# Kernel optimization log

Hardware: AMD Instinct MI355X
Metric: run time of the kernel (lower is better)

The kernel has to match this reference:

```python
"""One inference step of a 1-layer hybrid streaming encoder (Hymba-style parallel head groups).

Layer: h += W_out[ rms(conv group) | rms(attn group) ] over one combined in-projection of rms(h);
       h += squared-ReLU MLP(rms(h)); final RMSNorm.
Conv group: y = B * dwconv3(C * U) (causal, width 3).
Attn group: chunk-causal sliding-window GQA (8 q heads, 2 kv heads, hd 64). A query in chunk c sees
  chunks c-2..c (window 128 = two whole past chunks plus its own chunk) plus the 16 pinned meta-token
  rows. It uses learned per-head sinks and a shared T5 relative-position bias (32 buckets).
16 learned meta tokens are prepended to each new stream (positions 0..15) and dropped from y_prompt.

Inputs:
  x_prompt (BATCH, SEQ, D_MODEL), x_sample (DEC_BATCH, DEC_SEQ, D_MODEL)
  cache_k / cache_v        (DEPTH, DEC_BATCH, min(WINDOW, PAST_LEN), N_KV_HEADS, HEAD_DIM)
  cache_meta_k / _meta_v   (DEPTH, DEC_BATCH, N_META, N_KV_HEADS, HEAD_DIM)
  state_conv               (DEPTH, DEC_BATCH, CONV_W-1, CONV_DIM)   last conv-input rows
  weights (see setup_inputs)
Outputs (tuple):
  y_prompt       (BATCH, SEQ, D_MODEL)
  y_sample       (DEC_BATCH, DEC_SEQ, D_MODEL)
  p_k, p_v       (DEPTH, BATCH, min(WINDOW, SEQ), N_KV_HEADS, HEAD_DIM)   prompt window rows
  p_meta_k, p_meta_v (DEPTH, BATCH, N_META, N_KV_HEADS, HEAD_DIM)       pinned meta rows
  p_conv         (DEPTH, BATCH, CONV_W-1, CONV_DIM)
  s_k, s_v       (DEPTH, DEC_BATCH, DEC_SEQ, N_KV_HEADS, HEAD_DIM)       new rows of the sample
  s_conv         (DEPTH, DEC_BATCH, CONV_W-1, CONV_DIM)
"""
import math
import jax, jax.numpy as jnp
from jax import lax

D_MODEL = 1024
BATCH = 8
SEQ = 8192
DEPTH = 1
DEC_BATCH = 16
DEC_SEQ = 32
PAST_LEN = 4096

CHUNK = 64
N_META = 16
CONV_DIM = D_MODEL // 2
CONV_W = 3
N_HEADS = 8
N_KV_HEADS = 2
HEAD_DIM = 64
GROUP = N_HEADS // N_KV_HEADS
Q_DIM = N_HEADS * HEAD_DIM
KV_DIM = N_KV_HEADS * HEAD_DIM
MIX_DIM = CONV_DIM + Q_DIM
IN_DIM = 3 * CONV_DIM + Q_DIM + 2 * KV_DIM
WINDOW = 128
WIN_CHUNKS = WINDOW // CHUNK
N_BUCKETS = 32
MAX_DISTANCE = 128
D_FF = 4 * D_MODEL
EPS = 1e-6
SPLITS = [CONV_DIM, 2 * CONV_DIM, 3 * CONV_DIM, 3 * CONV_DIM + Q_DIM, 3 * CONV_DIM + Q_DIM + KV_DIM]


def rms_norm(x, g):
    xf = x.astype(jnp.float32)
    y = xf * lax.rsqrt(jnp.mean(xf * xf, axis=-1, keepdims=True) + EPS)
    return (y * g.astype(jnp.float32)).astype(x.dtype)


def t5_bucket(rp):
    nb = N_BUCKETS // 2
    max_exact = nb // 2
    ret = jnp.where(rp > 0, nb, 0)
    n = jnp.abs(rp)
    nf = jnp.maximum(n, 1).astype(jnp.float32)
    large = max_exact + (jnp.log(nf / max_exact) / math.log(MAX_DISTANCE / max_exact) * (nb - max_exact)).astype(jnp.int32)
    large = jnp.minimum(large, nb - 1)
    return ret + jnp.where(n < max_exact, n, large)


def rel_bias(table, q_pos, k_pos):
    b = table[t5_bucket(k_pos - q_pos)]
    b = jnp.moveaxis(b, -1, -3)
    return b.reshape(b.shape[:-3] + (N_KV_HEADS, GROUP) + b.shape[-2:]).astype(jnp.float32)


def sink_attention(q, k, v, bias, sinks, mask=None):
    s = jnp.einsum("...qhgd,...khd->...hgqk", q.astype(jnp.float32), k.astype(jnp.float32)) * (HEAD_DIM ** -0.5) + bias
    if mask is not None:
        s = jnp.where(mask, s, -jnp.inf)
    sink = sinks.astype(jnp.float32).reshape(N_KV_HEADS, GROUP, 1, 1)
    m = jnp.maximum(jnp.max(s, axis=-1, keepdims=True), sink)
    p = jnp.exp(s - m)
    denom = jnp.sum(p, axis=-1, keepdims=True) + jnp.exp(sink - m)
    o = jnp.einsum("...hgqk,...khd->...qhgd", p / denom, v.astype(jnp.float32))
    return o.astype(q.dtype)


def causal_conv(up, w, length):
    y = up[:, 0:length] * w[0]
    for j in range(1, CONV_W):
        y = y + up[:, j:j + length] * w[j]
    return y


def in_projection(xn, w_in):
    return jnp.split(xn @ w_in, SPLITS, axis=-1)


def prompt_mixer(xn, w_in, conv_w, sinks, table):
    bsz, L, _ = xn.shape
    b, c, u, q, k, v = in_projection(xn, w_in)
    uc = c * u
    up = jnp.pad(uc, ((0, 0), (CONV_W - 1, 0), (0, 0)))
    y_conv = b * causal_conv(up, conv_w, L)
    conv_state = uc[:, L - (CONV_W - 1):]
    q = q.reshape(bsz, L, N_KV_HEADS, GROUP, HEAD_DIM)
    k = k.reshape(bsz, L, N_KV_HEADS, HEAD_DIM)
    v = v.reshape(bsz, L, N_KV_HEADS, HEAD_DIM)
    km, vm = k[:, :N_META], v[:, :N_META]
    pm = jnp.arange(N_META, dtype=jnp.int32)
    o_meta = sink_attention(q[:, :N_META], km, vm, rel_bias(table, pm[:, None], pm[None, :]), sinks)
    S = L - N_META
    nc = S // CHUNK
    qf = q[:, N_META:].reshape(bsz, nc, CHUNK, N_KV_HEADS, GROUP, HEAD_DIM)

    def band(t):
        tp = jnp.pad(t, ((0, 0), (WIN_CHUNKS * CHUNK, 0), (0, 0), (0, 0)))
        tp = tp.reshape(bsz, nc + WIN_CHUNKS, CHUNK, N_KV_HEADS, HEAD_DIM)
        return jnp.concatenate([tp[:, j:j + nc] for j in range(WIN_CHUNKS + 1)], axis=2)

    def with_meta(tm, t):
        tmb = jnp.broadcast_to(tm[:, None], (bsz, nc) + tm.shape[1:])
        return jnp.concatenate([tmb, band(t)], axis=2)

    kf = with_meta(km, k[:, N_META:])
    vf = with_meta(vm, v[:, N_META:])
    ci = jnp.arange(nc, dtype=jnp.int32)[:, None, None]
    qi = jnp.arange(CHUNK, dtype=jnp.int32)[None, :, None]
    r = jnp.arange((WIN_CHUNKS + 1) * CHUNK, dtype=jnp.int32)[None, None, :]
    frame_k = ci * CHUNK - WIN_CHUNKS * CHUNK + r
    q_pos = N_META + ci * CHUNK + qi
    k_pos = jnp.concatenate([jnp.broadcast_to(pm[None, None, :], (nc, 1, N_META)), N_META + frame_k], axis=-1)
    valid = jnp.concatenate([jnp.ones((nc, 1, N_META), dtype=bool), frame_k >= 0], axis=-1)
    bias = rel_bias(table, q_pos, k_pos)
    o_f = sink_attention(qf, kf, vf, bias, sinks, valid[:, None, None])
    y_attn = jnp.concatenate([o_meta.reshape(bsz, N_META, Q_DIM), o_f.reshape(bsz, S, Q_DIM)], axis=1)
    n_keep = min(WINDOW, S)
    return y_conv, y_attn, k[:, L - n_keep:], v[:, L - n_keep:], km, vm, conv_state


def sample_mixer(xn, w_in, conv_w, sinks, table, ck, cv, cmk, cmv, conv_state):
    bsz, S, _ = xn.shape
    b, c, u, q, k, v = in_projection(xn, w_in)
    uc = c * u
    up = jnp.concatenate([conv_state.astype(uc.dtype), uc], axis=1)
    y_conv = b * causal_conv(up, conv_w, S)
    new_conv = up[:, S:]
    q = q.reshape(bsz, S, N_KV_HEADS, GROUP, HEAD_DIM)
    k = k.reshape(bsz, S, N_KV_HEADS, HEAD_DIM)
    v = v.reshape(bsz, S, N_KV_HEADS, HEAD_DIM)
    n_win = ck.shape[1]
    k_all = jnp.concatenate([cmk.astype(k.dtype), ck.astype(k.dtype), k], axis=1)
    v_all = jnp.concatenate([cmv.astype(v.dtype), cv.astype(v.dtype), v], axis=1)
    q_pos = N_META + PAST_LEN + jnp.arange(S, dtype=jnp.int32)[:, None]
    k_pos = jnp.concatenate([
        jnp.arange(N_META, dtype=jnp.int32),
        N_META + PAST_LEN - n_win + jnp.arange(n_win, dtype=jnp.int32),
        N_META + PAST_LEN + jnp.arange(S, dtype=jnp.int32)])[None, :]
    o = sink_attention(q, k_all, v_all, rel_bias(table, q_pos, k_pos), sinks)
    return y_conv, o.reshape(bsz, S, Q_DIM), k, v, new_conv


def merge(y_conv, y_attn, g_conv, g_attn, w_out):
    return jnp.concatenate([rms_norm(y_conv, g_conv), rms_norm(y_attn, g_attn)], axis=-1) @ w_out


def sq_relu_mlp(x, w_up, w_down):
    h = jax.nn.relu(x @ w_up)
    return (h * h) @ w_down


def setup_inputs(seed: int = 0) -> dict:
    key = jax.random.key(seed)
    ks = jax.random.split(key, 20)
    n_win = min(WINDOW, PAST_LEN)
    f32 = jnp.float32
    nrm = lambda k, s, sc: jax.random.normal(k, s, f32) * sc
    gain = lambda k, s: 1.0 + 0.02 * jax.random.normal(k, s, f32)
    return {
        "x_prompt": nrm(ks[0], (BATCH, SEQ, D_MODEL), 1.0),
        "x_sample": nrm(ks[1], (DEC_BATCH, DEC_SEQ, D_MODEL), 1.0),
        "cache_k": nrm(ks[2], (DEPTH, DEC_BATCH, n_win, N_KV_HEADS, HEAD_DIM), 1.0),
        "cache_v": nrm(ks[3], (DEPTH, DEC_BATCH, n_win, N_KV_HEADS, HEAD_DIM), 1.0),
        "cache_meta_k": nrm(ks[4], (DEPTH, DEC_BATCH, N_META, N_KV_HEADS, HEAD_DIM), 1.0),
        "cache_meta_v": nrm(ks[5], (DEPTH, DEC_BATCH, N_META, N_KV_HEADS, HEAD_DIM), 1.0),
        "state_conv": nrm(ks[6], (DEPTH, DEC_BATCH, CONV_W - 1, CONV_DIM), 1.0),
        "meta_tokens": nrm(ks[7], (N_META, D_MODEL), 1.0),
        "norm_mix": gain(ks[8], (DEPTH, D_MODEL)),
        "w_in": nrm(ks[9], (DEPTH, D_MODEL, IN_DIM), D_MODEL ** -0.5),
        "conv_w": nrm(ks[10], (DEPTH, CONV_W, CONV_DIM), CONV_W ** -0.5),
        "attn_sinks": nrm(ks[11], (DEPTH, N_HEADS), 0.5),
        "rel_bias_table": nrm(ks[12], (N_BUCKETS, N_HEADS), 0.2),
        "norm_conv_out": gain(ks[13], (DEPTH, CONV_DIM)),
        "norm_attn_out": gain(ks[14], (DEPTH, Q_DIM)),
        "w_out": nrm(ks[15], (DEPTH, MIX_DIM, D_MODEL), MIX_DIM ** -0.5),
        "norm_mlp": gain(ks[16], (DEPTH, D_MODEL)),
        "w_up": nrm(ks[17], (DEPTH, D_MODEL, D_FF), D_MODEL ** -0.5),
        "w_down": nrm(ks[18], (DEPTH, D_FF, D_MODEL), D_FF ** -0.5),
        "norm_final": gain(ks[19], (D_MODEL,)),
    }


def reference(x_prompt, x_sample, cache_k, cache_v, cache_meta_k, cache_meta_v, state_conv, meta_tokens,
              norm_mix, w_in, conv_w, attn_sinks, rel_bias_table, norm_conv_out, norm_attn_out, w_out,
              norm_mlp, w_up, w_down, norm_final):
    bsz = x_prompt.shape[0]
    hp = jnp.concatenate([jnp.broadcast_to(meta_tokens.astype(x_prompt.dtype)[None], (bsz, N_META, D_MODEL)), x_prompt], axis=1)
    hs = x_sample
    pk, pv, pmk, pmv, pc, sk, sv, sc = [], [], [], [], [], [], [], []
    for l in range(DEPTH):
        yc, ya, kw, vw, mk, mv, cs = prompt_mixer(rms_norm(hp, norm_mix[l]), w_in[l], conv_w[l], attn_sinks[l], rel_bias_table)
        hp = hp + merge(yc, ya, norm_conv_out[l], norm_attn_out[l], w_out[l])
        hp = hp + sq_relu_mlp(rms_norm(hp, norm_mlp[l]), w_up[l], w_down[l])
        pk.append(kw); pv.append(vw); pmk.append(mk); pmv.append(mv); pc.append(cs)
        yc, ya, kn, vn, cn = sample_mixer(rms_norm(hs, norm_mix[l]), w_in[l], conv_w[l], attn_sinks[l], rel_bias_table,
                                          cache_k[l], cache_v[l], cache_meta_k[l], cache_meta_v[l], state_conv[l])
        hs = hs + merge(yc, ya, norm_conv_out[l], norm_attn_out[l], w_out[l])
        hs = hs + sq_relu_mlp(rms_norm(hs, norm_mlp[l]), w_up[l], w_down[l])
        sk.append(kn); sv.append(vn); sc.append(cn)
    y_prompt = rms_norm(hp, norm_final)[:, N_META:]
    y_sample = rms_norm(hs, norm_final)
    return (y_prompt, y_sample, jnp.stack(pk), jnp.stack(pv), jnp.stack(pmk), jnp.stack(pmv), jnp.stack(pc),
            jnp.stack(sk), jnp.stack(sv), jnp.stack(sc))
```

## Files before the change

### kernel.hip

```cpp
#include <hip/hip_runtime.h>
#include <cstdio>
#include <cstdint>
namespace pg8 {
#define PG8_LAS __attribute__((address_space(3)))
typedef unsigned short bf16_t;
typedef short bf16x8 __attribute__((ext_vector_type(8)));
typedef float f32x4 __attribute__((ext_vector_type(4)));
typedef unsigned u32x4 __attribute__((ext_vector_type(4)));
constexpr int BM = 256, BK = 64, HALF = 128, HTB = HALF * BK * 2  , STAGE_BYTES = 8 * HTB, NXCD = 8, WGM = 8;

__host__ __device__ __forceinline__ int lds_byte(int r, int c) { const int st = (r >> 4) * 2 + (c >> 5), rr = r & 15, cc = c & 31, ob = rr * 64 + cc * 2; return st * 1024 + (ob ^ (((ob >> 9) & 1) << 5)); }
__host__ __device__ __forceinline__ void stage_rc(int b, int& R, int& C) { const int st = b / 1024, sb = b % 1024, swz = sb ^ (((sb >> 9) & 1) << 5); R = (st >> 1) * 16 + swz / 64; C = (st & 1) * 32 + (swz % 64) / 2; }
__host__ __device__ __forceinline__ int perm32(int rho) { const int n = rho >> 4, i = rho & 15; return 8 * (i >> 2) + 4 * n + (i & 3); }

struct Unit { int pm, pn, kofs, nt, ks; };
struct Gemm { const bf16_t* A; const bf16_t* Bt; int M, N, K; };

struct StaticOrder {
    int nM, nN, nwg, G, c;
    __host__ __device__ __forceinline__ void init(int M, int N, int G_, int c_) { nM = M / BM; nN = N / BM; nwg = nM * nN; G = G_; c = c_; }
    __host__ __device__ __forceinline__ bool next(int i, Unit& u) const {
        const long L = (long)i * G + c; if (L >= nwg) return false;
        int wgid = (int)L; { const int q = nwg / NXCD, r = nwg % NXCD, xcd = wgid % NXCD, off = wgid / NXCD; wgid = (xcd < r ? xcd * (q + 1) : r * (q + 1) + (xcd - r) * q) + off; }
        const int nig = WGM * nN, gid = wgid / nig, fm = gid * WGM, gsz = (nM - fm) < WGM ? (nM - fm) : WGM;
        u.pm = fm + ((wgid % nig) % gsz); u.pn = (wgid % nig) / gsz; return true;
    }
    __device__ __forceinline__ void a_ready(const Unit&) const {}
    __device__ __forceinline__ void done(const Unit&) const {}
};

template <int NMP, int NMS, int N, int K, int KSPLIT>
struct PhaseOrder {
    static constexpr int nN = N / BM, nwg = NMP * nN, ntfull = K / BK, nextra = NMS * nN * KSPLIT;
    int G, c;
    __device__ __forceinline__ void init(int G_, int c_) { G = G_; c = c_; }
    __device__ __forceinline__ Unit get(int i) const {
        const int L = i * G + c; Unit u;
        if (L < nwg) {
            int wgid = L; { constexpr int q = nwg / NXCD, r = nwg % NXCD; const int xcd = wgid % NXCD, off = wgid / NXCD; wgid = (xcd < r ? xcd * (q + 1) : r * (q + 1) + (xcd - r) * q) + off; }
            constexpr int nig = WGM * nN; const int gid = wgid / nig, fm = gid * WGM, gsz = (NMP - fm) < WGM ? (NMP - fm) : WGM;
            u.pm = fm + ((wgid % nig) % gsz); u.pn = (wgid % nig) / gsz; u.kofs = 0; u.nt = ntfull; u.ks = 0;
        } else {
            const int e = L - nwg;
            u.ks = e % KSPLIT; u.pn = (e / KSPLIT) % nN; u.pm = NMP + e / (KSPLIT * nN); u.nt = (e < nextra) ? ntfull / KSPLIT : 0; u.kofs = u.ks * (ntfull / KSPLIT) * BK;
        }
        return u;
    }
    __device__ __forceinline__ void a_ready(const Unit&) const {}
    __device__ __forceinline__ void done(const Unit&) const {}
};
__device__ __forceinline__ unsigned cvt_pk_bf16(float lo, float hi) { unsigned r; asm volatile("v_cvt_pk_bf16_f32 %0, %1, %2" : "=v"(r) : "v"(lo), "v"(hi)); return r; }
typedef unsigned u32x2 __attribute__((ext_vector_type(2)));
constexpr float RMS_EPS = 1e-6f;

struct EpiProj {
    static constexpr bool PERM = true, AFTER_DRAIN = false;
    bf16_t* O; int ldc;
    __device__ __forceinline__ void operator()(const f32x4 (&acc)[2][2][4][2], const Unit& u, int wr, int wc, int fr, int fq) const {
        const int row0 = u.pm * BM + wr * 64 + fr, col0 = u.pn * BM + wc * 32 + 8 * fq;
#pragma unroll
        for (int ai = 0; ai < 2; ++ai)
#pragma unroll
            for (int m = 0; m < 4; ++m) { bf16_t* rowp = O + (size_t)(row0 + ai * HALF + m * 16) * ldc + col0;
#pragma unroll
                for (int bj = 0; bj < 2; ++bj) { const f32x4 v0 = acc[ai][bj][m][0], v1 = acc[ai][bj][m][1];
                    u32x4 w; w.x = cvt_pk_bf16(v0[0], v0[1]); w.y = cvt_pk_bf16(v0[2], v0[3]); w.z = cvt_pk_bf16(v1[0], v1[1]); w.w = cvt_pk_bf16(v1[2], v1[3]);
                    *(u32x4*)(rowp + bj * HALF) = w; } }
    }
};
struct EpiUp {
    static constexpr bool PERM = true, AFTER_DRAIN = false;
    bf16_t* O; int ldc; const float* ssq;
    __device__ __forceinline__ void operator()(const f32x4 (&acc)[2][2][4][2], const Unit& u, int wr, int wc, int fr, int fq) const {
        const int row0 = u.pm * BM + wr * 64 + fr, col0 = u.pn * BM + wc * 32 + 8 * fq;
#pragma unroll
        for (int ai = 0; ai < 2; ++ai)
#pragma unroll
            for (int m = 0; m < 4; ++m) { const int row = row0 + ai * HALF + m * 16; bf16_t* rowp = O + (size_t)row * ldc + col0;
                const f32x4* sp = (const f32x4*)(ssq + (size_t)row * 16); const f32x4 s0 = sp[0], s1 = sp[1], s2 = sp[2], s3 = sp[3];
                const float tot = ((s0[0] + s0[1]) + (s0[2] + s0[3])) + ((s1[0] + s1[1]) + (s1[2] + s1[3])) + ((s2[0] + s2[1]) + (s2[2] + s2[3])) + ((s3[0] + s3[1]) + (s3[2] + s3[3]));
                const float rs = 1.0f / sqrtf(tot * (1.0f / 1024.0f) + RMS_EPS);
#pragma unroll
                for (int bj = 0; bj < 2; ++bj) { f32x4 v0 = acc[ai][bj][m][0] * rs, v1 = acc[ai][bj][m][1] * rs;
#pragma unroll
                    for (int e = 0; e < 4; ++e) { v0[e] = fmaxf(v0[e], 0.f); v0[e] *= v0[e]; v1[e] = fmaxf(v1[e], 0.f); v1[e] *= v1[e]; }
                    u32x4 w; w.x = cvt_pk_bf16(v0[0], v0[1]); w.y = cvt_pk_bf16(v0[2], v0[3]); w.z = cvt_pk_bf16(v1[0], v1[1]); w.w = cvt_pk_bf16(v1[2], v1[3]);
                    *(u32x4*)(rowp + bj * HALF) = w; } }
    }
};
struct EpiOut {
    static constexpr bool PERM = false, AFTER_DRAIN = false;
    const float* xp; const float* xs; float* out; bf16_t* xn; float* ssq; int nprompt;
    __device__ __forceinline__ void operator()(const f32x4 (&acc)[2][2][4][2], const Unit& u, int wr, int wc, int fr, int fq) const {
        const int col0 = u.pn * BM + wc * 32 + 4 * fq;
#pragma unroll
        for (int ai = 0; ai < 2; ++ai)
#pragma unroll
            for (int m = 0; m < 4; ++m) { const int row = u.pm * BM + ai * HALF + wr * 64 + m * 16 + fr;
                const float* base = (row < nprompt) ? xp + (size_t)row * 1024 : xs + (size_t)(row - nprompt) * 1024;
                float q = 0.f;
#pragma unroll
                for (int bj = 0; bj < 2; ++bj)
#pragma unroll
                    for (int n = 0; n < 2; ++n) { const int c = col0 + bj * HALF + n * 16; const f32x4 h = *(const f32x4*)(base + c) + acc[ai][bj][m][n];
                        *(f32x4*)(out + (size_t)row * 1024 + c) = h; u32x2 w; w.x = cvt_pk_bf16(h[0], h[1]); w.y = cvt_pk_bf16(h[2], h[3]); *(u32x2*)(xn + (size_t)row * 1024 + c) = w;
                        q += (h[0] * h[0] + h[1] * h[1]) + (h[2] * h[2] + h[3] * h[3]); }
                q += __shfl_xor(q, 16); q += __shfl_xor(q, 32);
                if (fq == 0) ssq[(size_t)row * 16 + u.pn * 4 + wc] = q; }
    }
};
struct EpiDown {
    static constexpr bool PERM = false, AFTER_DRAIN = false;
    float* out; float* slab; int nMp; int nsrows;
    __device__ __forceinline__ void operator()(const f32x4 (&acc)[2][2][4][2], const Unit& u, int wr, int wc, int fr, int fq) const {
        const int col0 = u.pn * BM + wc * 32 + 4 * fq;
        if (u.pm < nMp) {
#pragma unroll
            for (int ai = 0; ai < 2; ++ai)
#pragma unroll
                for (int m = 0; m < 4; ++m) { const int row = u.pm * BM + ai * HALF + wr * 64 + m * 16 + fr; float* rowp = out + (size_t)row * 1024 + col0;
#pragma unroll
                    for (int bj = 0; bj < 2; ++bj)
#pragma unroll
                        for (int n = 0; n < 2; ++n) { float* p = rowp + bj * HALF + n * 16; *(f32x4*)p = *(const f32x4*)p + acc[ai][bj][m][n]; } }
        } else {
            float* sl = slab + (size_t)u.ks * nsrows * 1024;
#pragma unroll
            for (int ai = 0; ai < 2; ++ai)
#pragma unroll
                for (int m = 0; m < 4; ++m) { const int row = (u.pm - nMp) * BM + ai * HALF + wr * 64 + m * 16 + fr; float* rowp = sl + (size_t)row * 1024 + col0;
#pragma unroll
                    for (int bj = 0; bj < 2; ++bj)
#pragma unroll
                        for (int n = 0; n < 2; ++n) *(f32x4*)(rowp + bj * HALF + n * 16) = acc[ai][bj][m][n]; }
        }
    }
};

template <class Epi, class Sched, bool ALIGN_EPI = false, bool SP2 = false>
__device__ __forceinline__ void gemm_phase(PG8_LAS unsigned char* lds, const Gemm g, const Sched& S, const Epi& E) {
    int tid_l = threadIdx.x; asm volatile("" : "+v"(tid_l));
    const int tid = tid_l, wid = __builtin_amdgcn_readfirstlane(tid >> 6), lane = tid & 63, wr = wid >> 2, wc = wid & 3, fr = lane & 15, fq = lane >> 4;
    const int K = g.K;
    unsigned voffA[2], voffB[2];
#pragma unroll
    for (int i = 0; i < 2; ++i) { int R, C; stage_rc(tid * 16 + i * 8192, R, C); const int Rb = Epi::PERM ? ((R & ~31) + perm32(R & 31)) : R;
        voffA[i] = (unsigned)(R * K + C) * 2u; voffB[i] = (unsigned)(Rb * K + C) * 2u; }
    const size_t kstep = (size_t)(BK * 2);
    const size_t hstep = (size_t)HALF * K * 2;
    const size_t tstep = 2 * hstep;
    const unsigned ldsw = (unsigned)wid * 1024u;
    const int aoff = lds_byte(wr * 64 + fr, fq * 8), boff = lds_byte(wc * 32 + fr, fq * 8);
#define PG8_SA(b, h) (((b) * 2 + (h)) * HTB)
#define PG8_SB(b, h) ((4 + (b) * 2 + (h)) * HTB)
#define PG8_STAGE(bufoff, gbase, voff) do { _Pragma("unroll") for (int _i = 0; _i < 2; ++_i) \
        __builtin_amdgcn_global_load_lds((const unsigned*)((const char*)(gbase) + (voff)[_i]), (PG8_LAS unsigned*)(lds + (bufoff) + ldsw + _i * 8192), 16, 0, 0); } while (0)
#define PG8_LDA(dst, b, h) do { _Pragma("unroll") for (int m = 0; m < 4; ++m) _Pragma("unroll") for (int k = 0; k < 2; ++k) dst[m][k] = *(const PG8_LAS bf16x8*)(lds + PG8_SA(b, h) + aoff + m * 2048 + k * 1024); } while (0)
#define PG8_LDB(dst, b, h) do { _Pragma("unroll") for (int n = 0; n < 2; ++n) _Pragma("unroll") for (int k = 0; k < 2; ++k) dst[n][k] = *(const PG8_LAS bf16x8*)(lds + PG8_SB(b, h) + boff + n * 2048 + k * 1024); } while (0)
#define PG8_MMA(ai, bj, At, Bt) do { __builtin_amdgcn_s_setprio(1); _Pragma("unroll") for (int m = 0; m < 4; ++m) _Pragma("unroll") for (int n = 0; n < 2; ++n) _Pragma("unroll") for (int k = 0; k < 2; ++k) \
        acc[ai][bj][m][n] = __builtin_amdgcn_mfma_f32_16x16x32_bf16(Bt[n][k], At[m][k], acc[ai][bj][m][n], 0, 0, 0); __builtin_amdgcn_s_setprio(0); } while (0)
#define PG8_WAIT_V(n) asm volatile("s_waitcnt vmcnt(" #n ")" ::: "memory")
#define PG8_WAIT_L(n) asm volatile("s_waitcnt lgkmcnt(" #n ")" ::: "memory")
#define PG8_BAR __builtin_amdgcn_s_barrier()
#define PG8_SCHED __builtin_amdgcn_sched_barrier(0)
    Unit cur = S.get(0), nxt; int ui = 0;
    if (cur.nt == 0) return;
    f32x4 acc[2][2][4][2];
#pragma unroll
    for (int a = 0; a < 2; ++a)
#pragma unroll
        for (int b = 0; b < 2; ++b)
#pragma unroll
            for (int m = 0; m < 4; ++m)
#pragma unroll
                for (int n = 0; n < 2; ++n) acc[a][b][m][n] = (f32x4){0.f, 0.f, 0.f, 0.f};
    bf16x8 At[4][2], B0[2][2], B1[2][2];
    const char* cA = (const char*)g.A + (size_t)cur.pm * tstep + (size_t)cur.kofs * 2; const char* cB = (const char*)g.Bt + (size_t)cur.pn * tstep + (size_t)cur.kofs * 2;
    S.a_ready(cur);
    if constexpr (SP2) {
        PG8_STAGE(PG8_SB(0, 0), cB, voffB); PG8_STAGE(PG8_SB(0, 1), cB + hstep, voffB); PG8_STAGE(PG8_SA(0, 0), cA, voffA); PG8_STAGE(PG8_SA(0, 1), cA + hstep, voffA);
        if (wr == 1) PG8_BAR;
        PG8_WAIT_V(2); PG8_BAR;
        PG8_STAGE(PG8_SB(1, 0), cB + kstep, voffB); PG8_STAGE(PG8_SA(1, 0), cA + kstep, voffA); PG8_STAGE(PG8_SB(1, 1), cB + hstep + kstep, voffB);
        PG8_WAIT_V(6); PG8_BAR;
    } else {
        PG8_STAGE(PG8_SB(0, 0), cB, voffB); PG8_STAGE(PG8_SA(0, 0), cA, voffA); PG8_STAGE(PG8_SB(0, 1), cB + hstep, voffB); PG8_STAGE(PG8_SA(0, 1), cA + hstep, voffA);
        if (wr == 1) PG8_BAR;
        PG8_WAIT_V(4); PG8_BAR;
        PG8_STAGE(PG8_SB(1, 0), cB + kstep, voffB); PG8_STAGE(PG8_SA(1, 0), cA + kstep, voffA); PG8_STAGE(PG8_SB(1, 1), cB + hstep + kstep, voffB);
        PG8_WAIT_V(6); PG8_BAR;
    }
    for (;;) {
        nxt = S.get(ui + 1); const bool has_next = nxt.nt != 0;
        const char* nA = has_next ? (const char*)g.A + (size_t)nxt.pm * tstep + (size_t)nxt.kofs * 2 : cA; const char* nB = has_next ? (const char*)g.Bt + (size_t)nxt.pn * tstep + (size_t)nxt.kofs * 2 : cB;
        const int nt = cur.nt;
        for (int t = 0; t < nt; t += 2) {
            const bool last = (t == nt - 2);
            const char* a1 = cA + (size_t)(t + 1) * kstep;
            const char* a2 = last ? nA : cA + (size_t)(t + 2) * kstep; const char* b2 = last ? nB : cB + (size_t)(t + 2) * kstep;
            const char* a3 = a2 + kstep; const char* b3 = b2 + kstep;
            if (last && has_next) S.a_ready(nxt);
            if constexpr (SP2) {
            PG8_LDB(B0, 0, 0); PG8_LDB(B1, 0, 1); PG8_SCHED; PG8_LDA(At, 0, 0); PG8_STAGE(PG8_SA(1, 1), a1 + hstep, voffA);
            PG8_WAIT_V(8); PG8_WAIT_L(0); PG8_BAR; PG8_MMA(0, 0, At, B0); PG8_MMA(0, 1, At, B1); PG8_BAR; PG8_SCHED;
            PG8_LDA(At, 0, 1); PG8_STAGE(PG8_SB(0, 0), b2, voffB); PG8_STAGE(PG8_SB(0, 1), b2 + hstep, voffB); PG8_STAGE(PG8_SA(0, 0), a2, voffA);
            PG8_WAIT_V(8); PG8_WAIT_L(0); PG8_BAR; PG8_MMA(1, 0, At, B0); PG8_MMA(1, 1, At, B1); PG8_BAR; PG8_SCHED;
            PG8_LDB(B0, 1, 0); PG8_LDB(B1, 1, 1); PG8_SCHED; PG8_LDA(At, 1, 0); PG8_STAGE(PG8_SA(0, 1), a2 + hstep, voffA);
            PG8_WAIT_V(8); PG8_WAIT_L(0); PG8_BAR; PG8_MMA(0, 0, At, B0); PG8_MMA(0, 1, At, B1); PG8_BAR; PG8_SCHED;
            PG8_LDA(At, 1, 1); PG8_STAGE(PG8_SB(1, 0), b3, voffB); PG8_STAGE(PG8_SB(1, 1), b3 + hstep, voffB); PG8_STAGE(PG8_SA(1, 0), a3, voffA);
            PG8_WAIT_V(8); PG8_WAIT_L(0); PG8_BAR; PG8_MMA(1, 0, At, B0); PG8_MMA(1, 1, At, B1); PG8_BAR; PG8_SCHED;
            } else {
            PG8_LDB(B0, 0, 0); PG8_SCHED; PG8_LDA(At, 0, 0); PG8_STAGE(PG8_SA(1, 1), a1 + hstep, voffA);
            PG8_WAIT_L(8); PG8_BAR; PG8_WAIT_L(0); PG8_MMA(0, 0, At, B0); PG8_BAR; PG8_SCHED;
            PG8_LDB(B1, 0, 1); PG8_STAGE(PG8_SB(0, 0), b2, voffB);
            PG8_BAR; PG8_WAIT_L(0); PG8_MMA(0, 1, At, B1); PG8_BAR;
            PG8_LDA(At, 0, 1); PG8_STAGE(PG8_SA(0, 0), a2, voffA);
            PG8_BAR; PG8_WAIT_L(0); PG8_MMA(1, 0, At, B0); PG8_BAR; PG8_SCHED;
            PG8_STAGE(PG8_SB(0, 1), b2 + hstep, voffB);
            PG8_WAIT_V(6); PG8_BAR; PG8_MMA(1, 1, At, B1); PG8_BAR;
            PG8_LDB(B0, 1, 0); PG8_SCHED; PG8_LDA(At, 1, 0); PG8_STAGE(PG8_SA(0, 1), a2 + hstep, voffA);
            PG8_WAIT_L(8); PG8_BAR; PG8_WAIT_L(0); PG8_MMA(0, 0, At, B0); PG8_BAR; PG8_SCHED;
            PG8_LDB(B1, 1, 1); PG8_STAGE(PG8_SB(1, 0), b3, voffB);
            PG8_BAR; PG8_WAIT_L(0); PG8_MMA(0, 1, At, B1); PG8_BAR;
            PG8_LDA(At, 1, 1); PG8_STAGE(PG8_SA(1, 0), a3, voffA);
            PG8_BAR; PG8_WAIT_L(0); PG8_MMA(1, 0, At, B0); PG8_BAR; PG8_SCHED;
            PG8_STAGE(PG8_SB(1, 1), b3 + hstep, voffB);
            PG8_WAIT_V(6); PG8_BAR; PG8_MMA(1, 1, At, B1); PG8_BAR;
            }
        }
        if constexpr (ALIGN_EPI) { if (wr == 0) PG8_BAR; }
        if constexpr (!Epi::AFTER_DRAIN) { E(acc, cur, wr, wc, fr, fq); S.done(cur); }
        if (!has_next) break;
#pragma unroll
        for (int a = 0; a < 2; ++a)
#pragma unroll
            for (int b = 0; b < 2; ++b)
#pragma unroll
                for (int m = 0; m < 4; ++m)
#pragma unroll
                    for (int n = 0; n < 2; ++n) acc[a][b][m][n] = (f32x4){0.f, 0.f, 0.f, 0.f};
        cur = nxt; cA = nA; cB = nB; ++ui;
        if constexpr (ALIGN_EPI) { if (wr == 1) PG8_BAR; }
    }
    PG8_WAIT_V(0);
    if constexpr (!ALIGN_EPI) { if (wr == 0) PG8_BAR; }
    PG8_BAR;
    if constexpr (Epi::AFTER_DRAIN) { E.fused(acc, cur, wr, wc, fr, fq, lds, wid, lane); S.done(cur); }
#undef PG8_SA
#undef PG8_SB
#undef PG8_STAGE
#undef PG8_LDA
#undef PG8_LDB
#undef PG8_MMA
#undef PG8_WAIT_V
#undef PG8_WAIT_L
#undef PG8_BAR
#undef PG8_SCHED
}
}

constexpr int D = 1024, NIN = 2304, FF = 4096;
constexpr int NB = 8, SEQ = 8192, NPROMPT = NB * SEQ;
constexpr int SB = 16, SS = 32, NSAMP = SB * SS;
constexpr int MTOT = NPROMPT + NSAMP;
constexpr int NMETA = 16, CONVD = 512, QD = 512, KVD = 128, HD = 64;
constexpr int COL_B = 0, COL_C = 512, COL_U = 1024, COL_Q = 1536, COL_K = 2048, COL_V = 2176;
constexpr float EPS = 1e-6f;
constexpr float LOG2E = 1.4426950408889634f;
constexpr float C2 = 0.125f * LOG2E;
constexpr size_t O_YP = 0, O_YS = 67108864, O_PK = 67633152, O_PV = 67764224, O_PMK = 67895296, O_PMV = 67911680, O_PC = 67928064, O_SK = 67936256, O_SV = 68001792, O_SC = 68067328, O_END = 68083712;
constexpr size_t MiB = 1u << 20;
constexpr size_t WS_CTL = 0, CTL_ZERO_BYTES = 64 * 1024;
constexpr size_t WS_WIN = 2 * MiB, WS_WOUT = 8 * MiB, WS_WUP = 10 * MiB, WS_WDN = 18 * MiB;
constexpr size_t WS_METAPROJ = 26 * MiB;
constexpr size_t WS_METAKV = 26 * MiB + 256 * 1024;
constexpr size_t WS_SSQ = 27 * MiB;
constexpr size_t WS_XN2 = 32 * MiB;
constexpr size_t WS_XN0 = 161 * MiB;
constexpr size_t WS_PROJ = 290 * MiB;
constexpr size_t WS_MIX = 581 * MiB;
constexpr size_t WS_HID = 161 * MiB;
constexpr size_t WS_SLAB = 678 * MiB;
constexpr size_t WS_END = 710 * MiB;
constexpr int DN_KSPLIT = 16;
static_assert(WS_SSQ + (size_t)MTOT * 16 * 4 <= WS_XN2 && WS_XN2 + (size_t)MTOT * D * 2 <= WS_XN0 && WS_XN0 + (size_t)MTOT * D * 2 <= WS_PROJ && WS_PROJ + (size_t)MTOT * NIN * 2 <= WS_MIX && WS_MIX + (size_t)MTOT * D * 2 <= WS_END && WS_HID + (size_t)MTOT * FF * 2 <= WS_END, "ws map");

constexpr int NWAVES = 8, NTHREADS = 512;
constexpr int LDS_BYTES = 147456;
constexpr int LDSCTL_OFF = 131072;

#define LAS __attribute__((address_space(3)))
typedef unsigned short bf16;
typedef unsigned v4u __attribute__((ext_vector_type(4)));
typedef float f32x4 __attribute__((ext_vector_type(4)));

__device__ __forceinline__ unsigned f2bf(float f) { unsigned u = __builtin_bit_cast(unsigned, f); return (u + 0x7fffu + ((u >> 16) & 1u)) >> 16; }
__device__ __forceinline__ unsigned pk2(float lo, float hi) { return f2bf(lo) | (f2bf(hi) << 16); }
__device__ __forceinline__ float bflo(unsigned w) { return __builtin_bit_cast(float, w << 16); }
__device__ __forceinline__ float bfhi(unsigned w) { return __builtin_bit_cast(float, w & 0xffff0000u); }
__device__ __forceinline__ float wave_sum(float v) {
#pragma unroll
    for (int o = 1; o < 64; o <<= 1) v += __shfl_xor(v, o);
    return v;
}

#define XB_TMO      128
#define XB_XCNT(j)  (256  + 64 * (j))
#define XB_XSUB(j)  (1280 + 64 * (j))
#define XB_XGEN(j)  (2304 + 64 * (j))
#define XB_TOP      3328
#define XB_TOPGEN   3392
#define XCD_BAR_WORDS 3456
#define XB_SPIN_CAP (1u << 18)

__device__ __forceinline__ unsigned xb_ld(unsigned* p)              { return __hip_atomic_load(p, __ATOMIC_RELAXED, __HIP_MEMORY_SCOPE_AGENT); }
__device__ __forceinline__ unsigned xb_add(unsigned* p, unsigned v) { return __hip_atomic_fetch_add(p, v, __ATOMIC_RELAXED, __HIP_MEMORY_SCOPE_AGENT); }
__device__ __forceinline__ unsigned xb_xcc_id() { return (unsigned)__builtin_amdgcn_s_getreg((3 << 11) | 20) & 0xFu; }
#define XB_SPIN(cond, bar) do { unsigned _sp = 0; while (cond) { __builtin_amdgcn_s_sleep(1); \
    if ((++_sp & 255u) == 0u) { if (xb_ld(&(bar)[XB_TMO])) break; if (_sp > XB_SPIN_CAP) { atomicAdd(&(bar)[XB_TMO], 1u); break; } } } } while (0)

struct XcdBarrier {
    unsigned* bar; unsigned x;
    volatile LAS unsigned* st;
};

__device__ __forceinline__ XcdBarrier xcd_barrier_post(unsigned* bar, volatile LAS unsigned* st) {
    XcdBarrier b; b.bar = bar; b.x = xb_xcc_id(); b.st = st;
    if (threadIdx.x == 0) (void)xb_add(&bar[XB_XCNT(b.x)], 1u);
    return b;
}
__device__ __forceinline__ void xcd_barrier_complete(unsigned* bar, unsigned x, unsigned& nloc, unsigned& nx) {
    const unsigned G = gridDim.x * gridDim.y * gridDim.z;
    unsigned sum, cnt, mine, sp = 0u;
    for (;;) {
        sum = 0u; cnt = 0u; mine = 0u;
#pragma unroll
        for (unsigned j = 0; j < 16; ++j) { const unsigned c = xb_ld(&bar[XB_XCNT(j)]); sum += c; cnt += (c > 0u) ? 1u : 0u; mine = (j == x) ? c : mine; }
        if (sum == G) break;
        __builtin_amdgcn_s_sleep(1);
        if ((++sp & 255u) == 0u) { if (xb_ld(&bar[XB_TMO])) break; if (sp > XB_SPIN_CAP) { atomicAdd(&bar[XB_TMO], 1u); break; } }
    }
    nloc = mine > 0u ? mine : 1u; nx = cnt > 0u ? cnt : 1u;
}

__device__ __forceinline__ void xcd_barrier(const XcdBarrier& b) {
    asm volatile("s_waitcnt vmcnt(0)" ::: "memory");
    __syncthreads();
    if (threadIdx.x == 0) {
        unsigned* bar = b.bar;
        __builtin_amdgcn_s_waitcnt(0);
        unsigned nloc = b.st[0], nx = b.st[1];
        if (nloc == 0u) { xcd_barrier_complete(bar, b.x, nloc, nx); b.st[0] = nloc; b.st[1] = nx; }
        const unsigned old = xb_add(&bar[XB_XSUB(b.x)], 1u);
        const unsigned gen = old / nloc;
        if (old + 1u == (gen + 1u) * nloc) {
            __builtin_amdgcn_fence(__ATOMIC_RELEASE, "agent");
            asm volatile("s_waitcnt vmcnt(0)" ::: "memory");
            const unsigned og = xb_add(&bar[XB_TOP], 1u);
            const unsigned tg = og / nx;
            if (og + 1u == (tg + 1u) * nx) xb_add(&bar[XB_TOPGEN], 1u);
            else XB_SPIN(xb_ld(&bar[XB_TOPGEN]) == tg, bar);
            __builtin_amdgcn_fence(__ATOMIC_ACQUIRE, "agent");
            xb_add(&bar[XB_XGEN(b.x)], 1u);
            asm volatile("s_waitcnt vmcnt(0)" ::: "memory");
        } else {
            XB_SPIN(xb_ld(&bar[XB_XGEN(b.x)]) == gen, bar);
            __builtin_amdgcn_fence(__ATOMIC_ACQUIRE, "agent");
            asm volatile("s_waitcnt vmcnt(0)" ::: "memory");
        }
    }
    __syncthreads();
}

struct Params {
    const float* in[20];
    float* out;
    unsigned char* ws;
};

__device__ __forceinline__ void p0_transpose_item(const float* W, int K, int N, bf16* WT, const float* gk, LAS float* scr, int item, int lane) {
    const int nblk = N / 32, kb = item / nblk, nb = item % nblk, k0 = 64 * kb, n0 = 32 * nb;
#pragma unroll 8
    for (int i = 0; i < 32; ++i) { const int kk = 2 * i + (lane >> 5); float v = W[(size_t)(k0 + kk) * N + n0 + (lane & 31)]; if (gk) v *= gk[k0 + kk]; scr[kk * 33 + (lane & 31)] = v; }
    asm volatile("s_waitcnt lgkmcnt(0)" ::: "memory");
    const int c = lane & 7;
#pragma unroll
    for (int j = 0; j < 4; ++j) { const int n = (lane >> 3) + 8 * j; const LAS float* s = scr + (8 * c) * 33 + n;
        v4u o; o.x = pk2(s[0 * 33], s[1 * 33]); o.y = pk2(s[2 * 33], s[3 * 33]); o.z = pk2(s[4 * 33], s[5 * 33]); o.w = pk2(s[6 * 33], s[7 * 33]);
        *(v4u*)(WT + (size_t)(n0 + n) * K + k0 + 8 * c) = o; }
    asm volatile("s_waitcnt lgkmcnt(0)" ::: "memory");
}
__device__ __forceinline__ void rms_row_to_bf16(const float* xrow, const float* g, bf16* orow, int lane) {
    const f32x4* xr = (const f32x4*)xrow + lane; const f32x4* gr = (const f32x4*)g + lane;
    f32x4 v[4]; float s = 0.f;
#pragma unroll
    for (int j = 0; j < 4; ++j) { v[j] = xr[64 * j]; s += (v[j].x * v[j].x + v[j].y * v[j].y) + (v[j].z * v[j].z + v[j].w * v[j].w); }
    const float rstd = 1.0f / sqrtf(wave_sum(s) * (1.f / D) + EPS);
    unsigned long long* o8 = (unsigned long long*)orow + lane;
#pragma unroll
    for (int j = 0; j < 4; ++j) { const f32x4 gg = gr[64 * j];
        o8[64 * j] = (unsigned long long)pk2(v[j].x * rstd * gg.x, v[j].y * rstd * gg.y) | ((unsigned long long)pk2(v[j].z * rstd * gg.z, v[j].w * rstd * gg.w) << 32); }
}

__device__ __forceinline__ int t5_bucket(int rel) {
    const int n = rel < 0 ? -rel : rel; int ret = rel > 0 ? 16 : 0;
    if (n < 8) return ret + n;
    int large = (31 - __clz(n * n)) + 2; if (large > 15) large = 15;
    return ret + large;
}


typedef float f32x16 __attribute__((ext_vector_type(16)));
typedef short bf16x8v __attribute__((ext_vector_type(8)));
typedef short v4i16_t __attribute__((ext_vector_type(4)));
template <int NQT>
__device__ __forceinline__ void attn_core(LAS unsigned char* KIMG, LAS unsigned char* VIMG, const LAS float* BREL, LAS float* SSQX, const bf16* PROJ, bf16* MIX, const float* g_attn, const float* sinks,
                                          size_t row0, int kt0, int ntiles, int metaoff, int wave, int lane) {
    asm volatile("" : "+v"(lane));
    const int h = wave, kvh = h >> 2, q = lane & 31, hh = lane >> 5;
    bf16x8v qf[NQT][4];
#pragma unroll
    for (int qt = 0; qt < NQT; ++qt)
#pragma unroll
        for (int ks = 0; ks < 4; ++ks) qf[qt][ks] = *(const bf16x8v*)(PROJ + (row0 + 32 * qt + q) * NIN + COL_Q + 64 * h + 16 * ks + 8 * hh);
    f32x16 O[NQT][2]; float m[NQT], l[NQT];
    const float sink2 = sinks[h] * LOG2E;
#pragma unroll
    for (int qt = 0; qt < NQT; ++qt) { m[qt] = sink2; l[qt] = hh == 0 ? 1.f : 0.f;
#pragma unroll
        for (int dt = 0; dt < 2; ++dt)
#pragma unroll
            for (int r = 0; r < 16; ++r) O[qt][dt][r] = 0.f; }
    const int kswz = q & 15;
    int koff[4];
#pragma unroll
    for (int ks = 0; ks < 4; ++ks) koff[ks] = q * 256 + (((kvh * 8 + ks * 2 + hh) ^ kswz) << 4);
    const int G4 = lane >> 4, i16 = lane & 15, vsw = (i16 >> 2) & 3;
    int voff[2];
#pragma unroll
    for (int dt = 0; dt < 2; ++dt) voff[dt] = (4 * (G4 >> 1) + (i16 >> 2)) * 256 + ((((kvh * 2 + dt) ^ vsw) << 6) | ((G4 & 1) * 32 + (i16 & 3) * 8));
    for (int kt = kt0; kt < ntiles; ++kt) {
        bf16x8v kf[4], vf[2][2];
#pragma unroll
        for (int ks = 0; ks < 4; ++ks) kf[ks] = *(const LAS bf16x8v*)(KIMG + kt * 8192 + koff[ks]);
#pragma unroll
        for (int dt = 0; dt < 2; ++dt)
#pragma unroll
            for (int s = 0; s < 2; ++s) {
                const v4i16_t a = __builtin_amdgcn_ds_read_tr16_b64_v4i16((LAS v4i16_t*)(VIMG + kt * 8192 + s * 4096 + voff[dt]));
                const v4i16_t bq = __builtin_amdgcn_ds_read_tr16_b64_v4i16((LAS v4i16_t*)(VIMG + kt * 8192 + s * 4096 + 2048 + voff[dt]));
                vf[dt][s] = (bf16x8v){a[0], a[1], a[2], a[3], bq[0], bq[1], bq[2], bq[3]}; }
        const bool lastt = (kt == ntiles - 1);
#pragma unroll
        for (int qt = 0; qt < NQT; ++qt) {
            f32x16 S;
#pragma unroll
            for (int r = 0; r < 16; ++r) S[r] = 0.f;
#pragma unroll
            for (int ks = 0; ks < 4; ++ks) S = __builtin_amdgcn_mfma_f32_32x32x16_bf16(kf[ks], qf[qt][ks], S, 0, 0, 0);
            const int i = 32 * qt + q;
            float tmax;
            if (!lastt) {
                const LAS float* bp = BREL + h * 256 + (32 * kt + 63 + 4 * hh - i);
#pragma unroll
                for (int r = 0; r < 16; ++r) S[r] = S[r] * C2 + bp[(r & 3) + 8 * (r >> 2)];
                tmax = S[0];
#pragma unroll
                for (int r = 1; r < 16; ++r) tmax = fmaxf(tmax, S[r]);
            } else {
#pragma unroll
                for (int r = 0; r < 8; ++r) { const int kr = (r & 3) + 8 * (r >> 2) + 4 * hh; int rel = kr - metaoff - i; rel = rel < -191 ? -191 : rel; S[r] = S[r] * C2 + BREL[h * 256 + rel + 191]; }
                tmax = S[0];
#pragma unroll
                for (int r = 1; r < 8; ++r) tmax = fmaxf(tmax, S[r]);
#pragma unroll
                for (int r = 8; r < 16; ++r) S[r] = -INFINITY;
            }
            tmax = fmaxf(tmax, __shfl_xor(tmax, 32));
            const float mn = fmaxf(m[qt], tmax), sc = __builtin_amdgcn_exp2f(m[qt] - mn); m[qt] = mn;
            float psum = 0.f;
#pragma unroll
            for (int r = 0; r < 16; ++r) { S[r] = __builtin_amdgcn_exp2f(S[r] - mn); psum += S[r]; }
            l[qt] = l[qt] * sc + psum;
#pragma unroll
            for (int dt = 0; dt < 2; ++dt)
#pragma unroll
                for (int r = 0; r < 16; ++r) O[qt][dt][r] *= sc;
            bf16x8v pf[2];
#pragma unroll
            for (int s = 0; s < 2; ++s) { v4u w; w.x = pg8::cvt_pk_bf16(S[8 * s + 0], S[8 * s + 1]); w.y = pg8::cvt_pk_bf16(S[8 * s + 2], S[8 * s + 3]); w.z = pg8::cvt_pk_bf16(S[8 * s + 4], S[8 * s + 5]); w.w = pg8::cvt_pk_bf16(S[8 * s + 6], S[8 * s + 7]);
                pf[s] = __builtin_bit_cast(bf16x8v, w); }
#pragma unroll
            for (int dt = 0; dt < 2; ++dt)
#pragma unroll
                for (int s = 0; s < 2; ++s) O[qt][dt] = __builtin_amdgcn_mfma_f32_32x32x16_bf16(vf[dt][s], pf[s], O[qt][dt], 0, 0, 0);
        }
    }
#pragma unroll
    for (int qt = 0; qt < NQT; ++qt) {
        const float lt = l[qt] + __shfl_xor(l[qt], 32), inv = 1.0f / lt; float ss = 0.f;
#pragma unroll
        for (int dt = 0; dt < 2; ++dt)
#pragma unroll
            for (int r = 0; r < 16; ++r) { O[qt][dt][r] *= inv; ss += O[qt][dt][r] * O[qt][dt][r]; }
        ss += __shfl_xor(ss, 32);
        if (hh == 0) SSQX[h * 64 + 32 * qt + q] = ss;
    }
    __syncthreads();
#pragma unroll
    for (int qt = 0; qt < NQT; ++qt) {
        float tot = 0.f;
#pragma unroll
        for (int h2 = 0; h2 < 8; ++h2) tot += SSQX[h2 * 64 + 32 * qt + q];
        const float rstd = 1.0f / sqrtf(tot * (1.f / QD) + EPS);
        bf16* mrow = MIX + (row0 + 32 * qt + q) * D + CONVD + 64 * h;
#pragma unroll
        for (int dt = 0; dt < 2; ++dt)
#pragma unroll
            for (int g4 = 0; g4 < 4; ++g4) { const int d0 = 32 * dt + 8 * g4 + 4 * hh; const f32x4 gv = *(const f32x4*)(g_attn + 64 * h + d0);
                pg8::u32x2 w; w.x = pg8::cvt_pk_bf16(O[qt][dt][4 * g4 + 0] * rstd * gv.x, O[qt][dt][4 * g4 + 1] * rstd * gv.y); w.y = pg8::cvt_pk_bf16(O[qt][dt][4 * g4 + 2] * rstd * gv.z, O[qt][dt][4 * g4 + 3] * rstd * gv.w);
                *(pg8::u32x2*)(mrow + d0) = w; }
    }
}

__global__ void __launch_bounds__(NTHREADS, 2) fwd_kernel(Params p) {
    extern __shared__ __attribute__((aligned(16))) unsigned char lds_raw[];
    LAS unsigned char* lds = (LAS unsigned char*)lds_raw;
    const int tid = threadIdx.x, lane = tid & 63, wave = __builtin_amdgcn_readfirstlane(tid >> 6);
    const int G = gridDim.x, bid = blockIdx.x;
    if (tid < 16) ((LAS unsigned*)(lds + LDSCTL_OFF))[tid] = 0u;
    __syncthreads();
    const XcdBarrier bar = xcd_barrier_post((unsigned*)(*(unsigned char* const __attribute__((address_space(4)))*)((const __attribute__((address_space(4))) unsigned char*)__builtin_amdgcn_kernarg_segment_ptr() + 168) + WS_CTL) + 1024, (volatile LAS unsigned*)(lds + LDSCTL_OFF));
#define KARGS() const __attribute__((address_space(4))) unsigned char* ka_ = (const __attribute__((address_space(4))) unsigned char*)__builtin_amdgcn_kernarg_segment_ptr(); asm volatile("" : "+s"(ka_))
#define KIN(i) (*(const float* const __attribute__((address_space(4)))*)(ka_ + 8 * (i)))
#define KOUT() (*(float* const __attribute__((address_space(4)))*)(ka_ + 160))
#define KWS() (*(unsigned char* const __attribute__((address_space(4)))*)(ka_ + 168))
    {
        KARGS(); unsigned char* ws = KWS(); float* out = KOUT();
        const float* x_prompt = KIN(0); const float* x_sample = KIN(1); const float* meta_tokens = KIN(7); const float* g_mix = KIN(8); const float* w_in = KIN(9);
        const float* w_out = KIN(15); const float* g_mlp = KIN(16); const float* w_up = KIN(17); const float* w_down = KIN(18);
        bf16* WinT = (bf16*)(ws + WS_WIN); bf16* WoutT = (bf16*)(ws + WS_WOUT); bf16* WupT = (bf16*)(ws + WS_WUP); bf16* WdnT = (bf16*)(ws + WS_WDN);
        float* METAPROJ = (float*)(ws + WS_METAPROJ); bf16* METAKV = (bf16*)(ws + WS_METAKV); bf16* XN0 = (bf16*)(ws + WS_XN0);
        if (bid < NIN / 64) {
            LAS float* xnT = (LAS float*)lds;
            LAS float* red = (LAS float*)(lds + 65536);
            for (int rr = 0; rr < 2; ++rr) { const int r = 2 * wave + rr; const f32x4* xr = (const f32x4*)(meta_tokens + (size_t)r * D) + lane; const f32x4* gr = (const f32x4*)g_mix + lane;
                f32x4 v[4]; float s = 0.f;
#pragma unroll
                for (int j = 0; j < 4; ++j) { v[j] = xr[64 * j]; s += (v[j].x * v[j].x + v[j].y * v[j].y) + (v[j].z * v[j].z + v[j].w * v[j].w); }
                const float rstd = 1.0f / sqrtf(wave_sum(s) * (1.f / D) + EPS);
#pragma unroll
                for (int j = 0; j < 4; ++j) { const f32x4 gg = gr[64 * j]; const int k = 4 * lane + 256 * j;
                    xnT[(k + 0) * 16 + r] = v[j].x * rstd * gg.x; xnT[(k + 1) * 16 + r] = v[j].y * rstd * gg.y; xnT[(k + 2) * 16 + r] = v[j].z * rstd * gg.z; xnT[(k + 3) * 16 + r] = v[j].w * rstd * gg.w; } }
            __syncthreads();
            const int n = 64 * bid + lane; float acc[16];
#pragma unroll
            for (int r = 0; r < 16; ++r) acc[r] = 0.f;
            for (int k = 128 * wave; k < 128 * wave + 128; ++k) { const float wv = w_in[(size_t)k * NIN + n]; const LAS f32x4* xs = (const LAS f32x4*)(xnT + k * 16);
#pragma unroll
                for (int q = 0; q < 4; ++q) { const f32x4 xv = xs[q]; acc[4 * q + 0] += xv.x * wv; acc[4 * q + 1] += xv.y * wv; acc[4 * q + 2] += xv.z * wv; acc[4 * q + 3] += xv.w * wv; } }
#pragma unroll
            for (int r = 0; r < 16; ++r) red[(wave * 16 + r) * 64 + lane] = acc[r];
            __syncthreads();
            for (int o = tid; o < 1024; o += NTHREADS) { const int r = o >> 6, l = o & 63; float s = 0.f;
#pragma unroll
                for (int w = 0; w < 8; ++w) s += red[(w * 16 + r) * 64 + l];
                const int nn = 64 * bid + l; METAPROJ[r * NIN + nn] = s;
                if (nn >= COL_K) { const int kc = nn - COL_K; METAKV[r * 256 + kc] = (bf16)f2bf(s);
                    float* dst = (kc < 128) ? out + O_PMK + r * 128 + kc : out + O_PMV + r * 128 + (kc - 128);
#pragma unroll
                    for (int b = 0; b < NB; ++b) dst[(size_t)b * NMETA * 128] = s; } }
            __syncthreads();
        }
        LAS float* scr = (LAS float*)(lds + wave * 16384);
        const int gw = bid * NWAVES + wave, NGW = G * NWAVES;
        constexpr int I_IN = (D / 64) * (NIN / 32), I_OUT = (D / 64) * (D / 32), I_UP = (D / 64) * (FF / 32), I_DN = (FF / 64) * (D / 32);
        constexpr int NITEMS = I_IN + I_OUT + I_UP + I_DN;
        for (int it = gw; it < NITEMS; it += NGW) {
            int r = it;
            if (r < I_IN) { p0_transpose_item(w_in, D, NIN, WinT, nullptr, scr, r, lane); continue; } r -= I_IN;
            if (r < I_OUT) { p0_transpose_item(w_out, D, D, WoutT, nullptr, scr, r, lane); continue; } r -= I_OUT;
            if (r < I_UP) { p0_transpose_item(w_up, D, FF, WupT, g_mlp, scr, r, lane); continue; } r -= I_UP;
            p0_transpose_item(w_down, FF, D, WdnT, nullptr, scr, r, lane);
        }
        for (int m = gw; m < MTOT; m += NGW) {
            const float* xrow = (m < NPROMPT) ? x_prompt + (size_t)m * D : x_sample + (size_t)(m - NPROMPT) * D;
            rms_row_to_bf16(xrow, g_mix, XN0 + (size_t)m * D, lane);
        }
    }
    xcd_barrier(bar);

    {
        KARGS(); unsigned char* ws = KWS(); bf16* WinT = (bf16*)(ws + WS_WIN); bf16* XN0 = (bf16*)(ws + WS_XN0); bf16* PROJ = (bf16*)(ws + WS_PROJ);
        pg8::Gemm g{XN0, WinT, MTOT, NIN, D}; typedef pg8::PhaseOrder<NPROMPT / 256, NSAMP / 256, NIN, D, 1> Ord; Ord S; S.init(G, bid);
        pg8::EpiProj E{PROJ, NIN};
        pg8::gemm_phase<pg8::EpiProj, Ord, true, true>(lds, g, S, E);
    }
    xcd_barrier(bar);

    {
        KARGS(); unsigned char* ws = KWS(); float* out = KOUT();
        const float* cache_k = KIN(2); const float* cache_v = KIN(3); const float* cache_mk = KIN(4); const float* cache_mv = KIN(5); const float* state_conv = KIN(6);
        const float* conv_w = KIN(10); const float* sinks = KIN(11); const float* rel_table = KIN(12); const float* g_conv = KIN(13); const float* g_attn = KIN(14);
        const float* METAPROJ = (const float*)(ws + WS_METAPROJ); const bf16* METAKV = (const bf16*)(ws + WS_METAKV); const bf16* PROJ = (const bf16*)(ws + WS_PROJ); bf16* MIX = (bf16*)(ws + WS_MIX);
        LAS unsigned char* KIMG = lds;
        LAS unsigned char* VIMG = lds + 57344;
        LAS float* BREL = (LAS float*)(lds + 114688);
        LAS float* SSQX = (LAS float*)(lds + 114688 + 8192);
        for (int o = tid; o < 8 * 256; o += NTHREADS) { const int h = o >> 8, idx = o & 255; const int rel = idx - 191; BREL[o] = (idx < 255) ? rel_table[t5_bucket(rel) * 8 + h] * LOG2E : 0.f; }
        __syncthreads();
        const int NUNITS = NB * (SEQ / 64) + SB;
        for (int u = bid; u < NUNITS; u += G) {
            const bool isA = u < NB * (SEQ / 64);
            const int b = isA ? u / (SEQ / 64) : u - NB * (SEQ / 64);
            const int c = isA ? u % (SEQ / 64) : 0;
            const int ntok = isA ? 64 : 32, nwin = isA ? 192 : 160, nk = nwin + 16, ntiles = isA ? 7 : 6;
            const size_t row0 = isA ? (size_t)b * SEQ + 64 * c : (size_t)NPROMPT + 32 * b;
            for (int ch = tid; ch < ntiles * 32 * 32; ch += NTHREADS) { const int j = ch >> 5, cc = ch & 31;
                v4u val = (v4u){0u, 0u, 0u, 0u};
                if (j < nk) {
                    if (isA) {
                        if (j < 192) { const int tk = 64 * (c - 2) + j; if (tk >= 0) val = *(const v4u*)(PROJ + ((size_t)b * SEQ + tk) * NIN + COL_K + 8 * cc); }
                        else val = *(const v4u*)(METAKV + (j - 192) * 256 + 8 * cc);
                    } else {
                        const float* src = nullptr;
                        if (j < 128) src = (cc < 16 ? cache_k : cache_v) + ((size_t)b * 128 + j) * 128 + 8 * (cc & 15);
                        else if (j >= 160) src = (cc < 16 ? cache_mk : cache_mv) + ((size_t)b * 16 + (j - 160)) * 128 + 8 * (cc & 15);
                        if (src) { const f32x4 a = *(const f32x4*)src, bb = *(const f32x4*)(src + 4); val.x = pk2(a.x, a.y); val.y = pk2(a.z, a.w); val.z = pk2(bb.x, bb.y); val.w = pk2(bb.z, bb.w); }
                        else val = *(const v4u*)(PROJ + (row0 + (j - 128)) * NIN + COL_K + 8 * cc);
                    }
                }
                if (cc < 16) *(LAS v4u*)(KIMG + j * 256 + ((cc ^ (j & 15)) << 4)) = val;
                else { const int c2 = cc - 16; *(LAS v4u*)(VIMG + j * 256 + (((((c2 >> 2) ^ (j & 3)) << 2) | (c2 & 3)) << 4)) = val; } }
            __syncthreads();
            if (isA) { if (c >= 126) { for (int o = tid; o < 64 * 256; o += NTHREADS) { const int i = o >> 8, col = o & 255; const float v = __builtin_bit_cast(float, (unsigned)PROJ[(row0 + i) * NIN + COL_K + col] << 16); const int t = 64 * (c - 126) + i;
                    if (col < 128) out[O_PK + ((size_t)b * 128 + t) * 128 + col] = v; else out[O_PV + ((size_t)b * 128 + t) * 128 + (col - 128)] = v; } } }
            else { for (int o = tid; o < 32 * 256; o += NTHREADS) { const int i = o >> 8, col = o & 255; const float v = __builtin_bit_cast(float, (unsigned)PROJ[(row0 + i) * NIN + COL_K + col] << 16);
                    if (col < 128) out[O_SK + ((size_t)b * 32 + i) * 128 + col] = v; else out[O_SV + ((size_t)b * 32 + i) * 128 + (col - 128)] = v; } }
            if (isA) attn_core<2>(KIMG, VIMG, BREL, SSQX, PROJ, MIX, g_attn, sinks, row0, (c >= 2 ? 0 : 4 - 2 * c), 7, 16 + 64 * c, wave, lane);
            else     attn_core<1>(KIMG, VIMG, BREL, SSQX, PROJ, MIX, g_attn, sinks, row0, 0, 6, 16 + 4096, wave, lane);
            {
                const int tpw = ntok / 8, ch = 8 * lane;
                float w0[8], w1[8], w2[8], gc[8];
#pragma unroll
                for (int e = 0; e < 8; ++e) { w0[e] = conv_w[ch + e]; w1[e] = conv_w[CONVD + ch + e]; w2[e] = conv_w[2 * CONVD + ch + e]; gc[e] = g_conv[ch + e]; }
                float ua[8] = {0.f, 0.f, 0.f, 0.f, 0.f, 0.f, 0.f, 0.f}, ub[8] = {0.f, 0.f, 0.f, 0.f, 0.f, 0.f, 0.f, 0.f}, uc[8];
                for (int tt = -2; tt < tpw; ++tt) {
                    const int t = tpw * wave + tt;
                    const int tg = isA ? 64 * c + t : t;
                    if (tg >= 0) { const bf16* pr = PROJ + (isA ? (size_t)b * SEQ + tg : (size_t)NPROMPT + 32 * b + tg) * NIN;
                        const v4u cw = *(const v4u*)(pr + COL_C + ch), uw = *(const v4u*)(pr + COL_U + ch);
                        uc[0] = bflo(cw.x) * bflo(uw.x); uc[1] = bfhi(cw.x) * bfhi(uw.x); uc[2] = bflo(cw.y) * bflo(uw.y); uc[3] = bfhi(cw.y) * bfhi(uw.y);
                        uc[4] = bflo(cw.z) * bflo(uw.z); uc[5] = bfhi(cw.z) * bfhi(uw.z); uc[6] = bflo(cw.w) * bflo(uw.w); uc[7] = bfhi(cw.w) * bfhi(uw.w); }
                    else if (isA) { const float* mp = METAPROJ + (size_t)(16 + tg) * NIN;
#pragma unroll
                        for (int e = 0; e < 8; ++e) uc[e] = mp[COL_C + ch + e] * mp[COL_U + ch + e]; }
                    else { const float* sp = state_conv + ((size_t)b * 2 + (2 + tg)) * CONVD + ch;
#pragma unroll
                        for (int e = 0; e < 8; ++e) uc[e] = sp[e]; }
                    if (tt >= 0) {
                        const size_t row = row0 + t; const v4u bw = *(const v4u*)(PROJ + row * NIN + COL_B + ch);
                        float bv[8] = {bflo(bw.x), bfhi(bw.x), bflo(bw.y), bfhi(bw.y), bflo(bw.z), bfhi(bw.z), bflo(bw.w), bfhi(bw.w)};
                        float y[8]; float ss = 0.f;
#pragma unroll
                        for (int e = 0; e < 8; ++e) { y[e] = bv[e] * (w0[e] * ua[e] + w1[e] * ub[e] + w2[e] * uc[e]); ss += y[e] * y[e]; }
                        const float rstd = 1.0f / sqrtf(wave_sum(ss) * (1.f / CONVD) + EPS);
                        v4u w; w.x = pk2(y[0] * rstd * gc[0], y[1] * rstd * gc[1]); w.y = pk2(y[2] * rstd * gc[2], y[3] * rstd * gc[3]); w.z = pk2(y[4] * rstd * gc[4], y[5] * rstd * gc[5]); w.w = pk2(y[6] * rstd * gc[6], y[7] * rstd * gc[7]);
                        *(v4u*)(MIX + row * D + ch) = w;
                        const int last = isA ? (c == SEQ / 64 - 1 ? 64 : 1 << 30) : 32;
                        if (t >= last - 2) { float* dst = (isA ? out + O_PC + ((size_t)b * 2 + (t - (last - 2))) * CONVD : out + O_SC + ((size_t)b * 2 + (t - (last - 2))) * CONVD) + ch;
#pragma unroll
                            for (int e = 0; e < 8; ++e) dst[e] = uc[e]; }
                    }
#pragma unroll
                    for (int e = 0; e < 8; ++e) { ua[e] = ub[e]; ub[e] = uc[e]; }
                }
            }
            __syncthreads();
        }
    }
    xcd_barrier(bar);

    {
        KARGS(); unsigned char* ws = KWS(); float* out = KOUT(); const float* x_prompt = KIN(0); const float* x_sample = KIN(1);
        bf16* WoutT = (bf16*)(ws + WS_WOUT); bf16* MIX = (bf16*)(ws + WS_MIX); bf16* XN2 = (bf16*)(ws + WS_XN2); float* SSQ = (float*)(ws + WS_SSQ);
        pg8::Gemm g{MIX, WoutT, MTOT, D, D}; typedef pg8::PhaseOrder<NPROMPT / 256, NSAMP / 256, D, D, 1> Ord; Ord S; S.init(G, bid);
        pg8::EpiOut E{x_prompt, x_sample, out, XN2, SSQ, NPROMPT};
        pg8::gemm_phase<pg8::EpiOut, Ord, true, true>(lds, g, S, E);
    }
    xcd_barrier(bar);

    {
        KARGS(); unsigned char* ws = KWS(); bf16* WupT = (bf16*)(ws + WS_WUP); bf16* XN2 = (bf16*)(ws + WS_XN2); float* SSQ = (float*)(ws + WS_SSQ); bf16* HID = (bf16*)(ws + WS_HID);
        pg8::Gemm g{XN2, WupT, MTOT, FF, D}; typedef pg8::PhaseOrder<NPROMPT / 256, NSAMP / 256, FF, D, 1> Ord; Ord S; S.init(G, bid);
        pg8::EpiUp E{HID, FF, SSQ};
        pg8::gemm_phase<pg8::EpiUp, Ord, true, true>(lds, g, S, E);
    }
    xcd_barrier(bar);

    {
        KARGS(); unsigned char* ws = KWS(); float* out = KOUT(); bf16* WdnT = (bf16*)(ws + WS_WDN); bf16* HID = (bf16*)(ws + WS_HID);
        pg8::Gemm g{HID, WdnT, MTOT, D, FF}; typedef pg8::PhaseOrder<NPROMPT / 256, NSAMP / 256, D, FF, DN_KSPLIT> Ord; Ord S; S.init(G, bid);
        pg8::EpiDown E{out, (float*)(ws + WS_SLAB), NPROMPT / 256, NSAMP};
        pg8::gemm_phase<pg8::EpiDown, Ord, true, true>(lds, g, S, E);
    }
    xcd_barrier(bar);

    {
        KARGS(); unsigned char* ws = KWS(); float* out = KOUT(); const float* g_final = KIN(19);
        const int gw = bid * NWAVES + wave, NGW = G * NWAVES;
        for (int m = gw; m < MTOT; m += NGW) {
            f32x4* xr = (f32x4*)(out + (size_t)m * D) + lane; const f32x4* gr = (const f32x4*)g_final + lane;
            f32x4 v[4]; float s = 0.f;
#pragma unroll
            for (int j = 0; j < 4; ++j) v[j] = xr[64 * j];
            if (m >= NPROMPT) {
                const f32x4* sl = (const f32x4*)((const float*)(ws + WS_SLAB) + (size_t)(m - NPROMPT) * D) + lane;
                for (int ks = 0; ks < DN_KSPLIT; ++ks, sl += (size_t)NSAMP * D / 4) {
#pragma unroll
                    for (int j = 0; j < 4; ++j) v[j] += sl[64 * j]; } }
#pragma unroll
            for (int j = 0; j < 4; ++j) s += (v[j].x * v[j].x + v[j].y * v[j].y) + (v[j].z * v[j].z + v[j].w * v[j].w);
            const float rstd = 1.0f / sqrtf(wave_sum(s) * (1.f / D) + EPS);
#pragma unroll
            for (int j = 0; j < 4; ++j) { const f32x4 gg = gr[64 * j]; xr[64 * j] = v[j] * rstd * gg; }
        }
    }
}

extern "C" void kernel_launch(void* const* d_in, const int* in_sizes, int n_in, void* d_out, int out_size, void* d_ws, size_t ws_size, hipStream_t stream) {
    static int grid = 0;
    if (grid == 0) {
        if (n_in != 20 || in_sizes[0] != NPROMPT * D || out_size != (int)O_END || ws_size < WS_END) { fprintf(stderr, "kernel_launch: unexpected shapes (n_in %d, in0 %d, out %d, ws %zu)\n", n_in, n_in > 0 ? in_sizes[0] : -1, out_size, ws_size); grid = -1; return; }
        int dev = 0, cus = 0, per_cu = 0;
        if (hipGetDevice(&dev) != hipSuccess || hipDeviceGetAttribute(&cus, hipDeviceAttributeMultiprocessorCount, dev) != hipSuccess) { grid = -1; return; }
        if (hipFuncSetAttribute((const void*)fwd_kernel, hipFuncAttributeMaxDynamicSharedMemorySize, LDS_BYTES) != hipSuccess) { fprintf(stderr, "kernel_launch: hipFuncSetAttribute failed\n"); grid = -1; return; }
        if (hipOccupancyMaxActiveBlocksPerMultiprocessor(&per_cu, (const void*)fwd_kernel, NTHREADS, LDS_BYTES) != hipSuccess || per_cu < 1) { fprintf(stderr, "kernel_launch: occupancy query says %d blocks per CU\n", per_cu); (void)hipGetLastError(); grid = -1; return; }
        grid = cus;
    }
    if (grid < 0) return;
    Params p{};
    for (int i = 0; i < 20; ++i) p.in[i] = (const float*)d_in[i];
    p.out = (float*)d_out; p.ws = (unsigned char*)d_ws;
    if (hipMemsetAsync((char*)d_ws + WS_CTL, 0, CTL_ZERO_BYTES, stream) != hipSuccess) { fprintf(stderr, "kernel_launch: memset failed\n"); return; }
    hipLaunchKernelGGL(fwd_kernel, dim3(grid), dim3(NTHREADS), LDS_BYTES, stream, p);
    const hipError_t e = hipPeekAtLastError();
    if (e != hipSuccess) fprintf(stderr, "kernel_launch: launch failed: %s (grid %d)\n", hipGetErrorString(e), grid);
}
```

Measured before the change: 2.063 ms.

## Defer MLP rms scaling to final pass and drop fp32 residual round-trips

```diff
diff --git a/kernel.hip b/kernel.hip
--- a/kernel.hip
+++ b/kernel.hip
@@ -70,18 +70,15 @@
 };
 struct EpiUp {
     static constexpr bool PERM = true, AFTER_DRAIN = false;
-    bf16_t* O; int ldc; const float* ssq;
+    bf16_t* O; int ldc;
     __device__ __forceinline__ void operator()(const f32x4 (&acc)[2][2][4][2], const Unit& u, int wr, int wc, int fr, int fq) const {
         const int row0 = u.pm * BM + wr * 64 + fr, col0 = u.pn * BM + wc * 32 + 8 * fq;
 #pragma unroll
         for (int ai = 0; ai < 2; ++ai)
 #pragma unroll
-            for (int m = 0; m < 4; ++m) { const int row = row0 + ai * HALF + m * 16; bf16_t* rowp = O + (size_t)row * ldc + col0;
-                const f32x4* sp = (const f32x4*)(ssq + (size_t)row * 16); const f32x4 s0 = sp[0], s1 = sp[1], s2 = sp[2], s3 = sp[3];
-                const float tot = ((s0[0] + s0[1]) + (s0[2] + s0[3])) + ((s1[0] + s1[1]) + (s1[2] + s1[3])) + ((s2[0] + s2[1]) + (s2[2] + s2[3])) + ((s3[0] + s3[1]) + (s3[2] + s3[3]));
-                const float rs = 1.0f / sqrtf(tot * (1.0f / 1024.0f) + RMS_EPS);
-#pragma unroll
-                for (int bj = 0; bj < 2; ++bj) { f32x4 v0 = acc[ai][bj][m][0] * rs, v1 = acc[ai][bj][m][1] * rs;
+            for (int m = 0; m < 4; ++m) { bf16_t* rowp = O + (size_t)(row0 + ai * HALF + m * 16) * ldc + col0;
+#pragma unroll
+                for (int bj = 0; bj < 2; ++bj) { f32x4 v0 = acc[ai][bj][m][0], v1 = acc[ai][bj][m][1];
 #pragma unroll
                     for (int e = 0; e < 4; ++e) { v0[e] = fmaxf(v0[e], 0.f); v0[e] *= v0[e]; v1[e] = fmaxf(v1[e], 0.f); v1[e] *= v1[e]; }
                     u32x4 w; w.x = cvt_pk_bf16(v0[0], v0[1]); w.y = cvt_pk_bf16(v0[2], v0[3]); w.z = cvt_pk_bf16(v1[0], v1[1]); w.w = cvt_pk_bf16(v1[2], v1[3]);
@@ -90,7 +87,7 @@
 };
 struct EpiOut {
     static constexpr bool PERM = false, AFTER_DRAIN = false;
-    const float* xp; const float* xs; float* out; bf16_t* xn; float* ssq; int nprompt;
+    const float* xp; const float* xs; bf16_t* xn; float* ssq; int nprompt;
     __device__ __forceinline__ void operator()(const f32x4 (&acc)[2][2][4][2], const Unit& u, int wr, int wc, int fr, int fq) const {
         const int col0 = u.pn * BM + wc * 32 + 4 * fq;
 #pragma unroll
@@ -103,26 +100,27 @@
                 for (int bj = 0; bj < 2; ++bj)
 #pragma unroll
                     for (int n = 0; n < 2; ++n) { const int c = col0 + bj * HALF + n * 16; const f32x4 h = *(const f32x4*)(base + c) + acc[ai][bj][m][n];
-                        *(f32x4*)(out + (size_t)row * 1024 + c) = h; u32x2 w; w.x = cvt_pk_bf16(h[0], h[1]); w.y = cvt_pk_bf16(h[2], h[3]); *(u32x2*)(xn + (size_t)row * 1024 + c) = w;
+                        u32x2 w; w.x = cvt_pk_bf16(h[0], h[1]); w.y = cvt_pk_bf16(h[2], h[3]); *(u32x2*)(xn + (size_t)row * 1024 + c) = w;
                         q += (h[0] * h[0] + h[1] * h[1]) + (h[2] * h[2] + h[3] * h[3]); }
                 q += __shfl_xor(q, 16); q += __shfl_xor(q, 32);
                 if (fq == 0) ssq[(size_t)row * 16 + u.pn * 4 + wc] = q; }
     }
 };
 struct EpiDown {
-    static constexpr bool PERM = false, AFTER_DRAIN = false;
-    float* out; float* slab; int nMp; int nsrows;
+    static constexpr bool PERM = true, AFTER_DRAIN = false;
+    bf16_t* O; float* slab; int nMp; int nsrows;
     __device__ __forceinline__ void operator()(const f32x4 (&acc)[2][2][4][2], const Unit& u, int wr, int wc, int fr, int fq) const {
-        const int col0 = u.pn * BM + wc * 32 + 4 * fq;
+        const int col0 = u.pn * BM + wc * 32 + 8 * fq;
         if (u.pm < nMp) {
+            const int row0 = u.pm * BM + wr * 64 + fr;
 #pragma unroll
             for (int ai = 0; ai < 2; ++ai)
 #pragma unroll
-                for (int m = 0; m < 4; ++m) { const int row = u.pm * BM + ai * HALF + wr * 64 + m * 16 + fr; float* rowp = out + (size_t)row * 1024 + col0;
-#pragma unroll
-                    for (int bj = 0; bj < 2; ++bj)
-#pragma unroll
-                        for (int n = 0; n < 2; ++n) { float* p = rowp + bj * HALF + n * 16; *(f32x4*)p = *(const f32x4*)p + acc[ai][bj][m][n]; } }
+                for (int m = 0; m < 4; ++m) { bf16_t* rowp = O + (size_t)(row0 + ai * HALF + m * 16) * 1024 + col0;
+#pragma unroll
+                    for (int bj = 0; bj < 2; ++bj) { const f32x4 v0 = acc[ai][bj][m][0], v1 = acc[ai][bj][m][1];
+                        u32x4 w; w.x = cvt_pk_bf16(v0[0], v0[1]); w.y = cvt_pk_bf16(v0[2], v0[3]); w.z = cvt_pk_bf16(v1[0], v1[1]); w.w = cvt_pk_bf16(v1[2], v1[3]);
+                        *(u32x4*)(rowp + bj * HALF) = w; } }
         } else {
             float* sl = slab + (size_t)u.ks * nsrows * 1024;
 #pragma unroll
@@ -132,7 +130,7 @@
 #pragma unroll
                     for (int bj = 0; bj < 2; ++bj)
 #pragma unroll
-                        for (int n = 0; n < 2; ++n) *(f32x4*)(rowp + bj * HALF + n * 16) = acc[ai][bj][m][n]; }
+                        for (int n = 0; n < 2; ++n) *(f32x4*)(rowp + bj * HALF + n * 4) = acc[ai][bj][m][n]; }
         }
     }
 };
@@ -281,9 +279,10 @@
 constexpr size_t WS_MIX = 581 * MiB;
 constexpr size_t WS_HID = 161 * MiB;
 constexpr size_t WS_SLAB = 678 * MiB;
-constexpr size_t WS_END = 710 * MiB;
+constexpr size_t WS_MLP = 710 * MiB;
+constexpr size_t WS_END = 839 * MiB;
 constexpr int DN_KSPLIT = 16;
-static_assert(WS_SSQ + (size_t)MTOT * 16 * 4 <= WS_XN2 && WS_XN2 + (size_t)MTOT * D * 2 <= WS_XN0 && WS_XN0 + (size_t)MTOT * D * 2 <= WS_PROJ && WS_PROJ + (size_t)MTOT * NIN * 2 <= WS_MIX && WS_MIX + (size_t)MTOT * D * 2 <= WS_END && WS_HID + (size_t)MTOT * FF * 2 <= WS_END, "ws map");
+static_assert(WS_SSQ + (size_t)MTOT * 16 * 4 <= WS_XN2 && WS_XN2 + (size_t)MTOT * D * 2 <= WS_XN0 && WS_XN0 + (size_t)MTOT * D * 2 <= WS_PROJ && WS_PROJ + (size_t)MTOT * NIN * 2 <= WS_MIX && WS_MIX + (size_t)MTOT * D * 2 <= WS_MLP && WS_MLP + (size_t)MTOT * D * 2 <= WS_END && WS_HID + (size_t)MTOT * FF * 2 <= WS_SLAB, "ws map");
 
 constexpr int NWAVES = 8, NTHREADS = 512;
 constexpr int LDS_BYTES = 147456;
@@ -378,6 +377,12 @@
     unsigned char* ws;
 };
 
+typedef const __attribute__((address_space(4))) unsigned char* kargp_t;
+#define KARGS() kargp_t ka_ = (kargp_t)__builtin_amdgcn_kernarg_segment_ptr(); asm volatile("" : "+s"(ka_))
+#define KIN(i) (*(const float* const __attribute__((address_space(4)))*)(ka_ + 8 * (i)))
+#define KOUT() (*(float* const __attribute__((address_space(4)))*)(ka_ + 160))
+#define KWS() (*(unsigned char* const __attribute__((address_space(4)))*)(ka_ + 168))
+
 __device__ __forceinline__ void p0_transpose_item(const float* W, int K, int N, bf16* WT, const float* gk, LAS float* scr, int item, int lane) {
     const int nblk = N / 32, kb = item / nblk, nb = item % nblk, k0 = 64 * kb, n0 = 32 * nb;
 #pragma unroll 8
@@ -415,14 +420,8 @@
 typedef short v4i16_t __attribute__((ext_vector_type(4)));
 template <int NQT>
 __device__ __forceinline__ void attn_core(LAS unsigned char* KIMG, LAS unsigned char* VIMG, const LAS float* BREL, LAS float* SSQX, const bf16* PROJ, bf16* MIX, const float* g_attn, const float* sinks,
-                                          size_t row0, int kt0, int ntiles, int metaoff, int wave, int lane) {
-    asm volatile("" : "+v"(lane));
+                                          size_t row0, int kt0, int ntiles, int metaoff, int wave, int lane, const bf16x8v (&qf)[NQT][4]) {
     const int h = wave, kvh = h >> 2, q = lane & 31, hh = lane >> 5;
-    bf16x8v qf[NQT][4];
-#pragma unroll
-    for (int qt = 0; qt < NQT; ++qt)
-#pragma unroll
-        for (int ks = 0; ks < 4; ++ks) qf[qt][ks] = *(const bf16x8v*)(PROJ + (row0 + 32 * qt + q) * NIN + COL_Q + 64 * h + 16 * ks + 8 * hh);
     f32x16 O[NQT][2]; float m[NQT], l[NQT];
     const float sink2 = sinks[h] * LOG2E;
 #pragma unroll
@@ -523,20 +522,103 @@
     }
 }
 
+
+template <bool ISA>
+__device__ __forceinline__ void p2_unit(int b, int c, LAS unsigned char* lds, kargp_t ka_, int tid, int wave, int lane) {
+    unsigned char* ws = KWS(); const bf16* PROJ = (const bf16*)(ws + WS_PROJ); bf16* MIX = (bf16*)(ws + WS_MIX);
+    constexpr int NQT = ISA ? 2 : 1, TPW = ISA ? 8 : 4, NIT = ISA ? 14 : 12, NTILES = ISA ? 7 : 6;
+    LAS unsigned char* KIMG = lds; LAS unsigned char* VIMG = lds + 57344; const LAS float* BREL = (const LAS float*)(lds + 114688); LAS float* SSQX = (LAS float*)(lds + 114688 + 8192);
+    asm volatile("" : "+v"(lane));
+    const size_t row0 = ISA ? (size_t)b * SEQ + 64 * c : (size_t)NPROMPT + 32 * b;
+    const int jr = tid >> 5, cc = tid & 31;
+    v4u sv[NIT]; f32x4 fa[9], fb[9];
+#pragma unroll
+    for (int it = 0; it < NIT; ++it) { const int j = jr + 16 * it; sv[it] = (v4u){0u, 0u, 0u, 0u};
+        if constexpr (ISA) {
+            if (it < 12) { const int tk = 64 * (c - 2) + j; if (tk >= 0) sv[it] = *(const v4u*)(PROJ + ((size_t)b * SEQ + tk) * NIN + COL_K + 8 * cc); }
+            else if (it == 12) sv[it] = *(const v4u*)((const bf16*)(ws + WS_METAKV) + (j - 192) * 256 + 8 * cc);
+        } else {
+            if (it < 8) { const float* src = (cc < 16 ? KIN(2) : KIN(3)) + ((size_t)b * 128 + j) * 128 + 8 * (cc & 15); fa[it] = *(const f32x4*)src; fb[it] = *(const f32x4*)(src + 4); }
+            else if (it < 10) sv[it] = *(const v4u*)(PROJ + (row0 + (j - 128)) * NIN + COL_K + 8 * cc);
+            else if (it == 10) { const float* src = (cc < 16 ? KIN(4) : KIN(5)) + ((size_t)b * 16 + (j - 160)) * 128 + 8 * (cc & 15); fa[8] = *(const f32x4*)src; fb[8] = *(const f32x4*)(src + 4); }
+        } }
+    {
+        const int ch = 8 * lane; const float* conv_w = KIN(10); const float* g_conv = KIN(13); float* out = KOUT();
+        float w0[8], w1[8], w2[8], gc[8];
+#pragma unroll
+        for (int e = 0; e < 8; ++e) { w0[e] = conv_w[ch + e]; w1[e] = conv_w[CONVD + ch + e]; w2[e] = conv_w[2 * CONVD + ch + e]; gc[e] = g_conv[ch + e]; }
+#pragma unroll 1
+        for (int hb = 0; hb < TPW / 4; ++hb) {
+            const int tb = TPW * wave + 4 * hb;
+            v4u cw[6], uw[6], bw[4];
+#pragma unroll
+            for (int k = 0; k < 6; ++k) { const int t = tb + k - 2; const int tg = ISA ? 64 * c + t : t; cw[k] = (v4u){0u, 0u, 0u, 0u}; uw[k] = cw[k];
+                if (tg >= 0) { const bf16* pr = PROJ + (ISA ? (size_t)b * SEQ + tg : (size_t)NPROMPT + 32 * b + tg) * NIN; cw[k] = *(const v4u*)(pr + COL_C + ch); uw[k] = *(const v4u*)(pr + COL_U + ch); } }
+#pragma unroll
+            for (int k = 0; k < 4; ++k) bw[k] = *(const v4u*)(PROJ + (row0 + tb + k) * NIN + COL_B + ch);
+            float ua[8] = {0.f, 0.f, 0.f, 0.f, 0.f, 0.f, 0.f, 0.f}, ub[8] = {0.f, 0.f, 0.f, 0.f, 0.f, 0.f, 0.f, 0.f}, uc[8];
+#pragma unroll
+            for (int k = 0; k < 6; ++k) {
+                const int t = tb + k - 2;
+                const int tg = ISA ? 64 * c + t : t;
+                if (tg >= 0) { const v4u a = cw[k], bq = uw[k];
+                    uc[0] = bflo(a.x) * bflo(bq.x); uc[1] = bfhi(a.x) * bfhi(bq.x); uc[2] = bflo(a.y) * bflo(bq.y); uc[3] = bfhi(a.y) * bfhi(bq.y);
+                    uc[4] = bflo(a.z) * bflo(bq.z); uc[5] = bfhi(a.z) * bfhi(bq.z); uc[6] = bflo(a.w) * bflo(bq.w); uc[7] = bfhi(a.w) * bfhi(bq.w); }
+                else if (ISA) { const float* mp = (const float*)(ws + WS_METAPROJ) + (size_t)(16 + tg) * NIN;
+#pragma unroll
+                    for (int e = 0; e < 8; ++e) uc[e] = mp[COL_C + ch + e] * mp[COL_U + ch + e]; }
+                else { const float* sp = KIN(6) + ((size_t)b * 2 + (2 + tg)) * CONVD + ch;
+#pragma unroll
+                    for (int e = 0; e < 8; ++e) uc[e] = sp[e]; }
+                if (k >= 2) {
+                    const size_t row = row0 + t; const v4u bq = bw[k - 2];
+                    const float bv[8] = {bflo(bq.x), bfhi(bq.x), bflo(bq.y), bfhi(bq.y), bflo(bq.z), bfhi(bq.z), bflo(bq.w), bfhi(bq.w)};
+                    float y[8]; float ss = 0.f;
+#pragma unroll
+                    for (int e = 0; e < 8; ++e) { y[e] = bv[e] * (w0[e] * ua[e] + w1[e] * ub[e] + w2[e] * uc[e]); ss += y[e] * y[e]; }
+                    const float rstd = 1.0f / sqrtf(wave_sum(ss) * (1.f / CONVD) + EPS);
+                    v4u w; w.x = pk2(y[0] * rstd * gc[0], y[1] * rstd * gc[1]); w.y = pk2(y[2] * rstd * gc[2], y[3] * rstd * gc[3]); w.z = pk2(y[4] * rstd * gc[4], y[5] * rstd * gc[5]); w.w = pk2(y[6] * rstd * gc[6], y[7] * rstd * gc[7]);
+                    *(v4u*)(MIX + row * D + ch) = w;
+                    const int last = ISA ? (c == SEQ / 64 - 1 ? 64 : 1 << 30) : 32;
+                    if (t >= last - 2) { float* dst = (ISA ? out + O_PC + ((size_t)b * 2 + (t - (last - 2))) * CONVD : out + O_SC + ((size_t)b * 2 + (t - (last - 2))) * CONVD) + ch;
+#pragma unroll
+                        for (int e = 0; e < 8; ++e) dst[e] = uc[e]; }
+                }
+#pragma unroll
+                for (int e = 0; e < 8; ++e) { ua[e] = ub[e]; ub[e] = uc[e]; }
+            }
+        }
+    }
+    bf16x8v qf[NQT][4];
+    { const int q = lane & 31, hh = lane >> 5;
+#pragma unroll
+      for (int qt = 0; qt < NQT; ++qt)
+#pragma unroll
+          for (int ks = 0; ks < 4; ++ks) qf[qt][ks] = *(const bf16x8v*)(PROJ + (row0 + 32 * qt + q) * NIN + COL_Q + 64 * wave + 16 * ks + 8 * hh); }
+    if (ISA) { if (c >= 126) { float* out = KOUT(); for (int o = tid; o < 64 * 256; o += NTHREADS) { const int i = o >> 8, col = o & 255; const float v = __builtin_bit_cast(float, (unsigned)PROJ[(row0 + i) * NIN + COL_K + col] << 16); const int t = 64 * (c - 126) + i;
+            if (col < 128) out[O_PK + ((size_t)b * 128 + t) * 128 + col] = v; else out[O_PV + ((size_t)b * 128 + t) * 128 + (col - 128)] = v; } } }
+    else { float* out = KOUT(); for (int o = tid; o < 32 * 256; o += NTHREADS) { const int i = o >> 8, col = o & 255; const float v = __builtin_bit_cast(float, (unsigned)PROJ[(row0 + i) * NIN + COL_K + col] << 16);
+            if (col < 128) out[O_SK + ((size_t)b * 32 + i) * 128 + col] = v; else out[O_SV + ((size_t)b * 32 + i) * 128 + (col - 128)] = v; } }
+    __syncthreads();
+#pragma unroll
+    for (int it = 0; it < NIT; ++it) { const int j = jr + 16 * it; v4u val = sv[it];
+        if constexpr (!ISA) { if (it < 8 || it == 10) { const f32x4 a = fa[it < 8 ? it : 8], bb = fb[it < 8 ? it : 8]; val.x = pk2(a.x, a.y); val.y = pk2(a.z, a.w); val.z = pk2(bb.x, bb.y); val.w = pk2(bb.z, bb.w); } }
+        if (cc < 16) *(LAS v4u*)(KIMG + j * 256 + ((cc ^ (j & 15)) << 4)) = val;
+        else { const int c2 = cc - 16; *(LAS v4u*)(VIMG + j * 256 + (((((c2 >> 2) ^ (j & 3)) << 2) | (c2 & 3)) << 4)) = val; } }
+    __syncthreads();
+    attn_core<NQT>(KIMG, VIMG, BREL, SSQX, PROJ, MIX, KIN(14), KIN(11), row0, ISA ? (c >= 2 ? 0 : 4 - 2 * c) : 0, NTILES, ISA ? 16 + 64 * c : 16 + 4096, wave, lane, qf);
+}
+
 __global__ void __launch_bounds__(NTHREADS, 2) fwd_kernel(Params p) {
     extern __shared__ __attribute__((aligned(16))) unsigned char lds_raw[];
     LAS unsigned char* lds = (LAS unsigned char*)lds_raw;
-    const int tid = threadIdx.x, lane = tid & 63, wave = __builtin_amdgcn_readfirstlane(tid >> 6);
+#define TIDVARS() int tid = threadIdx.x; asm volatile("" : "+v"(tid)); const int lane = tid & 63, wave = __builtin_amdgcn_readfirstlane(tid >> 6); (void)lane; (void)wave
     const int G = gridDim.x, bid = blockIdx.x;
-    if (tid < 16) ((LAS unsigned*)(lds + LDSCTL_OFF))[tid] = 0u;
+    if (threadIdx.x < 16) ((LAS unsigned*)(lds + LDSCTL_OFF))[threadIdx.x] = 0u;
     __syncthreads();
     const XcdBarrier bar = xcd_barrier_post((unsigned*)(*(unsigned char* const __attribute__((address_space(4)))*)((const __attribute__((address_space(4))) unsigned char*)__builtin_amdgcn_kernarg_segment_ptr() + 168) + WS_CTL) + 1024, (volatile LAS unsigned*)(lds + LDSCTL_OFF));
-#define KARGS() const __attribute__((address_space(4))) unsigned char* ka_ = (const __attribute__((address_space(4))) unsigned char*)__builtin_amdgcn_kernarg_segment_ptr(); asm volatile("" : "+s"(ka_))
-#define KIN(i) (*(const float* const __attribute__((address_space(4)))*)(ka_ + 8 * (i)))
-#define KOUT() (*(float* const __attribute__((address_space(4)))*)(ka_ + 160))
-#define KWS() (*(unsigned char* const __attribute__((address_space(4)))*)(ka_ + 168))
     {
-        KARGS(); unsigned char* ws = KWS(); float* out = KOUT();
+        TIDVARS(); KARGS(); unsigned char* ws = KWS(); float* out = KOUT();
         const float* x_prompt = KIN(0); const float* x_sample = KIN(1); const float* meta_tokens = KIN(7); const float* g_mix = KIN(8); const float* w_in = KIN(9);
         const float* w_out = KIN(15); const float* g_mlp = KIN(16); const float* w_up = KIN(17); const float* w_down = KIN(18);
         bf16* WinT = (bf16*)(ws + WS_WIN); bf16* WoutT = (bf16*)(ws + WS_WOUT); bf16* WupT = (bf16*)(ws + WS_WUP); bf16* WdnT = (bf16*)(ws + WS_WDN);
@@ -556,9 +638,13 @@
             const int n = 64 * bid + lane; float acc[16];
 #pragma unroll
             for (int r = 0; r < 16; ++r) acc[r] = 0.f;
-            for (int k = 128 * wave; k < 128 * wave + 128; ++k) { const float wv = w_in[(size_t)k * NIN + n]; const LAS f32x4* xs = (const LAS f32x4*)(xnT + k * 16);
-#pragma unroll
-                for (int q = 0; q < 4; ++q) { const f32x4 xv = xs[q]; acc[4 * q + 0] += xv.x * wv; acc[4 * q + 1] += xv.y * wv; acc[4 * q + 2] += xv.z * wv; acc[4 * q + 3] += xv.w * wv; } }
+            for (int k0 = 128 * wave; k0 < 128 * wave + 128; k0 += 8) { float wv[8];
+#pragma unroll
+                for (int kk = 0; kk < 8; ++kk) wv[kk] = w_in[(size_t)(k0 + kk) * NIN + n];
+#pragma unroll
+                for (int kk = 0; kk < 8; ++kk) { const LAS f32x4* xs = (const LAS f32x4*)(xnT + (k0 + kk) * 16);
+#pragma unroll
+                    for (int q = 0; q < 4; ++q) { const f32x4 xv = xs[q]; acc[4 * q + 0] += xv.x * wv[kk]; acc[4 * q + 1] += xv.y * wv[kk]; acc[4 * q + 2] += xv.z * wv[kk]; acc[4 * q + 3] += xv.w * wv[kk]; } } }
 #pragma unroll
             for (int r = 0; r < 16; ++r) red[(wave * 16 + r) * 64 + lane] = acc[r];
             __syncthreads();
@@ -583,9 +669,14 @@
             if (r < I_UP) { p0_transpose_item(w_up, D, FF, WupT, g_mlp, scr, r, lane); continue; } r -= I_UP;
             p0_transpose_item(w_down, FF, D, WdnT, nullptr, scr, r, lane);
         }
-        for (int m = gw; m < MTOT; m += NGW) {
-            const float* xrow = (m < NPROMPT) ? x_prompt + (size_t)m * D : x_sample + (size_t)(m - NPROMPT) * D;
-            rms_row_to_bf16(xrow, g_mix, XN0 + (size_t)m * D, lane);
+        {
+            const int nmw = (NIN / 64) * NWAVES; int m0, m1;
+            if (G == 256) { m0 = gw < nmw ? gw * 16 : nmw * 16 + (gw - nmw) * 35; m1 = m0 + (gw < nmw ? 16 : 35); } else { const int per = (MTOT + NGW - 1) / NGW; m0 = gw * per; m1 = m0 + per; }
+            if (m1 > MTOT) m1 = MTOT;
+            for (int m = m0; m < m1; ++m) {
+                const float* xrow = (m < NPROMPT) ? x_prompt + (size_t)m * D : x_sample + (size_t)(m - NPROMPT) * D;
+                rms_row_to_bf16(xrow, g_mix, XN0 + (size_t)m * D, lane);
+            }
         }
     }
     xcd_barrier(bar);
@@ -599,10 +690,7 @@
     xcd_barrier(bar);
 
     {
-        KARGS(); unsigned char* ws = KWS(); float* out = KOUT();
-        const float* cache_k = KIN(2); const float* cache_v = KIN(3); const float* cache_mk = KIN(4); const float* cache_mv = KIN(5); const float* state_conv = KIN(6);
-        const float* conv_w = KIN(10); const float* sinks = KIN(11); const float* rel_table = KIN(12); const float* g_conv = KIN(13); const float* g_attn = KIN(14);
-        const float* METAPROJ = (const float*)(ws + WS_METAPROJ); const bf16* METAKV = (const bf16*)(ws + WS_METAKV); const bf16* PROJ = (const bf16*)(ws + WS_PROJ); bf16* MIX = (bf16*)(ws + WS_MIX);
+        TIDVARS(); KARGS(); const float* rel_table = KIN(12);
         LAS unsigned char* KIMG = lds;
         LAS unsigned char* VIMG = lds + 57344;
         LAS float* BREL = (LAS float*)(lds + 114688);
@@ -611,119 +699,68 @@
         __syncthreads();
         const int NUNITS = NB * (SEQ / 64) + SB;
         for (int u = bid; u < NUNITS; u += G) {
-            const bool isA = u < NB * (SEQ / 64);
-            const int b = isA ? u / (SEQ / 64) : u - NB * (SEQ / 64);
-            const int c = isA ? u % (SEQ / 64) : 0;
-            const int ntok = isA ? 64 : 32, nwin = isA ? 192 : 160, nk = nwin + 16, ntiles = isA ? 7 : 6;
-            const size_t row0 = isA ? (size_t)b * SEQ + 64 * c : (size_t)NPROMPT + 32 * b;
-            for (int ch = tid; ch < ntiles * 32 * 32; ch += NTHREADS) { const int j = ch >> 5, cc = ch & 31;
-                v4u val = (v4u){0u, 0u, 0u, 0u};
-                if (j < nk) {
-                    if (isA) {
-                        if (j < 192) { const int tk = 64 * (c - 2) + j; if (tk >= 0) val = *(const v4u*)(PROJ + ((size_t)b * SEQ + tk) * NIN + COL_K + 8 * cc); }
-                        else val = *(const v4u*)(METAKV + (j - 192) * 256 + 8 * cc);
-                    } else {
-                        const float* src = nullptr;
-                        if (j < 128) src = (cc < 16 ? cache_k : cache_v) + ((size_t)b * 128 + j) * 128 + 8 * (cc & 15);
-                        else if (j >= 160) src = (cc < 16 ? cache_mk : cache_mv) + ((size_t)b * 16 + (j - 160)) * 128 + 8 * (cc & 15);
-                        if (src) { const f32x4 a = *(const f32x4*)src, bb = *(const f32x4*)(src + 4); val.x = pk2(a.x, a.y); val.y = pk2(a.z, a.w); val.z = pk2(bb.x, bb.y); val.w = pk2(bb.z, bb.w); }
-                        else val = *(const v4u*)(PROJ + (row0 + (j - 128)) * NIN + COL_K + 8 * cc);
-                    }
-                }
-                if (cc < 16) *(LAS v4u*)(KIMG + j * 256 + ((cc ^ (j & 15)) << 4)) = val;
-                else { const int c2 = cc - 16; *(LAS v4u*)(VIMG + j * 256 + (((((c2 >> 2) ^ (j & 3)) << 2) | (c2 & 3)) << 4)) = val; } }
-            __syncthreads();
-            if (isA) { if (c >= 126) { for (int o = tid; o < 64 * 256; o += NTHREADS) { const int i = o >> 8, col = o & 255; const float v = __builtin_bit_cast(float, (unsigned)PROJ[(row0 + i) * NIN + COL_K + col] << 16); const int t = 64 * (c - 126) + i;
-                    if (col < 128) out[O_PK + ((size_t)b * 128 + t) * 128 + col] = v; else out[O_PV + ((size_t)b * 128 + t) * 128 + (col - 128)] = v; } } }
-            else { for (int o = tid; o < 32 * 256; o += NTHREADS) { const int i = o >> 8, col = o & 255; const float v = __builtin_bit_cast(float, (unsigned)PROJ[(row0 + i) * NIN + COL_K + col] << 16);
-                    if (col < 128) out[O_SK + ((size_t)b * 32 + i) * 128 + col] = v; else out[O_SV + ((size_t)b * 32 + i) * 128 + (col - 128)] = v; } }
-            if (isA) attn_core<2>(KIMG, VIMG, BREL, SSQX, PROJ, MIX, g_attn, sinks, row0, (c >= 2 ? 0 : 4 - 2 * c), 7, 16 + 64 * c, wave, lane);
-            else     attn_core<1>(KIMG, VIMG, BREL, SSQX, PROJ, MIX, g_attn, sinks, row0, 0, 6, 16 + 4096, wave, lane);
-            {
-                const int tpw = ntok / 8, ch = 8 * lane;
-                float w0[8], w1[8], w2[8], gc[8];
-#pragma unroll
-                for (int e = 0; e < 8; ++e) { w0[e] = conv_w[ch + e]; w1[e] = conv_w[CONVD + ch + e]; w2[e] = conv_w[2 * CONVD + ch + e]; gc[e] = g_conv[ch + e]; }
-                float ua[8] = {0.f, 0.f, 0.f, 0.f, 0.f, 0.f, 0.f, 0.f}, ub[8] = {0.f, 0.f, 0.f, 0.f, 0.f, 0.f, 0.f, 0.f}, uc[8];
-                for (int tt = -2; tt < tpw; ++tt) {
-                    const int t = tpw * wave + tt;
-                    const int tg = isA ? 64 * c + t : t;
-                    if (tg >= 0) { const bf16* pr = PROJ + (isA ? (size_t)b * SEQ + tg : (size_t)NPROMPT + 32 * b + tg) * NIN;
-                        const v4u cw = *(const v4u*)(pr + COL_C + ch), uw = *(const v4u*)(pr + COL_U + ch);
-                        uc[0] = bflo(cw.x) * bflo(uw.x); uc[1] = bfhi(cw.x) * bfhi(uw.x); uc[2] = bflo(cw.y) * bflo(uw.y); uc[3] = bfhi(cw.y) * bfhi(uw.y);
-                        uc[4] = bflo(cw.z) * bflo(uw.z); uc[5] = bfhi(cw.z) * bfhi(uw.z); uc[6] = bflo(cw.w) * bflo(uw.w); uc[7] = bfhi(cw.w) * bfhi(uw.w); }
-                    else if (isA) { const float* mp = METAPROJ + (size_t)(16 + tg) * NIN;
-#pragma unroll
-                        for (int e = 0; e < 8; ++e) uc[e] = mp[COL_C + ch + e] * mp[COL_U + ch + e]; }
-                    else { const float* sp = state_conv + ((size_t)b * 2 + (2 + tg)) * CONVD + ch;
-#pragma unroll
-                        for (int e = 0; e < 8; ++e) uc[e] = sp[e]; }
-                    if (tt >= 0) {
-                        const size_t row = row0 + t; const v4u bw = *(const v4u*)(PROJ + row * NIN + COL_B + ch);
-                        float bv[8] = {bflo(bw.x), bfhi(bw.x), bflo(bw.y), bfhi(bw.y), bflo(bw.z), bfhi(bw.z), bflo(bw.w), bfhi(bw.w)};
-                        float y[8]; float ss = 0.f;
-#pragma unroll
-                        for (int e = 0; e < 8; ++e) { y[e] = bv[e] * (w0[e] * ua[e] + w1[e] * ub[e] + w2[e] * uc[e]); ss += y[e] * y[e]; }
-                        const float rstd = 1.0f / sqrtf(wave_sum(ss) * (1.f / CONVD) + EPS);
-                        v4u w; w.x = pk2(y[0] * rstd * gc[0], y[1] * rstd * gc[1]); w.y = pk2(y[2] * rstd * gc[2], y[3] * rstd * gc[3]); w.z = pk2(y[4] * rstd * gc[4], y[5] * rstd * gc[5]); w.w = pk2(y[6] * rstd * gc[6], y[7] * rstd * gc[7]);
-                        *(v4u*)(MIX + row * D + ch) = w;
-                        const int last = isA ? (c == SEQ / 64 - 1 ? 64 : 1 << 30) : 32;
-                        if (t >= last - 2) { float* dst = (isA ? out + O_PC + ((size_t)b * 2 + (t - (last - 2))) * CONVD : out + O_SC + ((size_t)b * 2 + (t - (last - 2))) * CONVD) + ch;
-#pragma unroll
-                            for (int e = 0; e < 8; ++e) dst[e] = uc[e]; }
-                    }
-#pragma unroll
-                    for (int e = 0; e < 8; ++e) { ua[e] = ub[e]; ub[e] = uc[e]; }
-                }
-            }
-            __syncthreads();
+            if (u < NB * (SEQ / 64)) p2_unit<true>(u / (SEQ / 64), u % (SEQ / 64), lds, ka_, tid, wave, lane);
+            else p2_unit<false>(u - NB * (SEQ / 64), 0, lds, ka_, tid, wave, lane);
         }
     }
     xcd_barrier(bar);
 
     {
-        KARGS(); unsigned char* ws = KWS(); float* out = KOUT(); const float* x_prompt = KIN(0); const float* x_sample = KIN(1);
+        KARGS(); unsigned char* ws = KWS(); const float* x_prompt = KIN(0); const float* x_sample = KIN(1);
         bf16* WoutT = (bf16*)(ws + WS_WOUT); bf16* MIX = (bf16*)(ws + WS_MIX); bf16* XN2 = (bf16*)(ws + WS_XN2); float* SSQ = (float*)(ws + WS_SSQ);
         pg8::Gemm g{MIX, WoutT, MTOT, D, D}; typedef pg8::PhaseOrder<NPROMPT / 256, NSAMP / 256, D, D, 1> Ord; Ord S; S.init(G, bid);
-        pg8::EpiOut E{x_prompt, x_sample, out, XN2, SSQ, NPROMPT};
+        pg8::EpiOut E{x_prompt, x_sample, XN2, SSQ, NPROMPT};
         pg8::gemm_phase<pg8::EpiOut, Ord, true, true>(lds, g, S, E);
     }
     xcd_barrier(bar);
 
     {
-        KARGS(); unsigned char* ws = KWS(); bf16* WupT = (bf16*)(ws + WS_WUP); bf16* XN2 = (bf16*)(ws + WS_XN2); float* SSQ = (float*)(ws + WS_SSQ); bf16* HID = (bf16*)(ws + WS_HID);
+        KARGS(); unsigned char* ws = KWS(); bf16* WupT = (bf16*)(ws + WS_WUP); bf16* XN2 = (bf16*)(ws + WS_XN2); bf16* HID = (bf16*)(ws + WS_HID);
         pg8::Gemm g{XN2, WupT, MTOT, FF, D}; typedef pg8::PhaseOrder<NPROMPT / 256, NSAMP / 256, FF, D, 1> Ord; Ord S; S.init(G, bid);
-        pg8::EpiUp E{HID, FF, SSQ};
+        pg8::EpiUp E{HID, FF};
         pg8::gemm_phase<pg8::EpiUp, Ord, true, true>(lds, g, S, E);
     }
     xcd_barrier(bar);
 
     {
-        KARGS(); unsigned char* ws = KWS(); float* out = KOUT(); bf16* WdnT = (bf16*)(ws + WS_WDN); bf16* HID = (bf16*)(ws + WS_HID);
+        KARGS(); unsigned char* ws = KWS(); bf16* WdnT = (bf16*)(ws + WS_WDN); bf16* HID = (bf16*)(ws + WS_HID);
         pg8::Gemm g{HID, WdnT, MTOT, D, FF}; typedef pg8::PhaseOrder<NPROMPT / 256, NSAMP / 256, D, FF, DN_KSPLIT> Ord; Ord S; S.init(G, bid);
-        pg8::EpiDown E{out, (float*)(ws + WS_SLAB), NPROMPT / 256, NSAMP};
+        pg8::EpiDown E{(bf16*)(ws + WS_MLP), (float*)(ws + WS_SLAB), NPROMPT / 256, NSAMP};
         pg8::gemm_phase<pg8::EpiDown, Ord, true, true>(lds, g, S, E);
     }
     xcd_barrier(bar);
 
     {
-        KARGS(); unsigned char* ws = KWS(); float* out = KOUT(); const float* g_final = KIN(19);
+        TIDVARS(); KARGS(); unsigned char* ws = KWS(); float* out = KOUT(); const float* g_final = KIN(19);
+        const bf16* XN2 = (const bf16*)(ws + WS_XN2); const bf16* MLP = (const bf16*)(ws + WS_MLP); const float* SSQ = (const float*)(ws + WS_SSQ); const float* SLAB = (const float*)(ws + WS_SLAB);
         const int gw = bid * NWAVES + wave, NGW = G * NWAVES;
         for (int m = gw; m < MTOT; m += NGW) {
-            f32x4* xr = (f32x4*)(out + (size_t)m * D) + lane; const f32x4* gr = (const f32x4*)g_final + lane;
-            f32x4 v[4]; float s = 0.f;
-#pragma unroll
-            for (int j = 0; j < 4; ++j) v[j] = xr[64 * j];
-            if (m >= NPROMPT) {
-                const f32x4* sl = (const f32x4*)((const float*)(ws + WS_SLAB) + (size_t)(m - NPROMPT) * D) + lane;
-                for (int ks = 0; ks < DN_KSPLIT; ++ks, sl += (size_t)NSAMP * D / 4) {
-#pragma unroll
-                    for (int j = 0; j < 4; ++j) v[j] += sl[64 * j]; } }
-#pragma unroll
-            for (int j = 0; j < 4; ++j) s += (v[j].x * v[j].x + v[j].y * v[j].y) + (v[j].z * v[j].z + v[j].w * v[j].w);
+            const v4u h0 = *((const v4u*)(XN2 + (size_t)m * D) + lane), h1 = *((const v4u*)(XN2 + (size_t)m * D) + 64 + lane);
+            float ssq1 = (lane < 16) ? SSQ[(size_t)m * 16 + lane] : 0.f;
+            float a[16];
+            if (m < NPROMPT) {
+                const v4u m0 = *((const v4u*)(MLP + (size_t)m * D) + lane), m1 = *((const v4u*)(MLP + (size_t)m * D) + 64 + lane);
+                a[0] = bflo(m0.x); a[1] = bfhi(m0.x); a[2] = bflo(m0.y); a[3] = bfhi(m0.y); a[4] = bflo(m0.z); a[5] = bfhi(m0.z); a[6] = bflo(m0.w); a[7] = bfhi(m0.w);
+                a[8] = bflo(m1.x); a[9] = bfhi(m1.x); a[10] = bflo(m1.y); a[11] = bfhi(m1.y); a[12] = bflo(m1.z); a[13] = bfhi(m1.z); a[14] = bflo(m1.w); a[15] = bfhi(m1.w);
+            } else {
+#pragma unroll
+                for (int e = 0; e < 16; ++e) a[e] = 0.f;
+                const float* sl = SLAB + (size_t)(m - NPROMPT) * D + 8 * lane;
+                for (int ks = 0; ks < DN_KSPLIT; ++ks, sl += (size_t)NSAMP * D) { const f32x4 s0 = *(const f32x4*)sl, s1 = *(const f32x4*)(sl + 4), s2 = *(const f32x4*)(sl + 512), s3 = *(const f32x4*)(sl + 516);
+                    a[0] += s0.x; a[1] += s0.y; a[2] += s0.z; a[3] += s0.w; a[4] += s1.x; a[5] += s1.y; a[6] += s1.z; a[7] += s1.w;
+                    a[8] += s2.x; a[9] += s2.y; a[10] += s2.z; a[11] += s2.w; a[12] += s3.x; a[13] += s3.y; a[14] += s3.z; a[15] += s3.w; } }
+            const float r2 = 1.0f / (wave_sum(ssq1) * (1.f / D) + EPS);
+            float h[16] = {bflo(h0.x), bfhi(h0.x), bflo(h0.y), bfhi(h0.y), bflo(h0.z), bfhi(h0.z), bflo(h0.w), bfhi(h0.w), bflo(h1.x), bfhi(h1.x), bflo(h1.y), bfhi(h1.y), bflo(h1.z), bfhi(h1.z), bflo(h1.w), bfhi(h1.w)};
+            float s = 0.f;
+#pragma unroll
+            for (int e = 0; e < 16; ++e) { h[e] += r2 * a[e]; s += h[e] * h[e]; }
             const float rstd = 1.0f / sqrtf(wave_sum(s) * (1.f / D) + EPS);
-#pragma unroll
-            for (int j = 0; j < 4; ++j) { const f32x4 gg = gr[64 * j]; xr[64 * j] = v[j] * rstd * gg; }
+            const f32x4* gp = (const f32x4*)(g_final + 8 * lane); const f32x4 g0 = gp[0], g1 = gp[1], g2 = gp[128], g3 = gp[129];
+            f32x4* op = (f32x4*)(out + (size_t)m * D + 8 * lane);
+            op[0] = (f32x4){h[0] * rstd * g0.x, h[1] * rstd * g0.y, h[2] * rstd * g0.z, h[3] * rstd * g0.w};
+            op[1] = (f32x4){h[4] * rstd * g1.x, h[5] * rstd * g1.y, h[6] * rstd * g1.z, h[7] * rstd * g1.w};
+            op[128] = (f32x4){h[8] * rstd * g2.x, h[9] * rstd * g2.y, h[10] * rstd * g2.z, h[11] * rstd * g2.w};
+            op[129] = (f32x4){h[12] * rstd * g3.x, h[13] * rstd * g3.y, h[14] * rstd * g3.z, h[15] * rstd * g3.w};
         }
     }
 }
```

New measurement: 1.804 ms. 12.5% less time.
